# Optimization experiments

Measured on AMD Instinct MI355X. Metric: run time of the kernel, lower is better.

## Reference

```python
"""Hybrid parallel-mixer backbone for a diffusion / flow-matching generator over latent tokens.

Inputs:
  x     (BATCH, SEQ, D_MODEL)      noisy latent tokens on a (SEQ // GRID_W) x GRID_W grid
  c     (BATCH, D_MODEL)           per-sample conditioning vector (timestep + pooled condition)
  ctx   (BATCH, CTX_LEN, D_MODEL)  context tokens, run as an un-noised prefix through the same layers
  c_ctx (D_MODEL,)                 learned constant modulation vector for context tokens
  plus per-layer parameters stacked on a leading DEPTH axis.
Output:
  (BATCH, SEQ, D_MODEL) latent stream after DEPTH layers.

Each layer: half-step SwiGLU -> parallel token mixing (HGRN2 | RWKV-7 | 2-D neighbourhood
attention | windowed GQA with sink) from one combined input projection, each branch projected to
D_MODEL, merged by per-channel sigmoid gates, one output projection -> half-step SwiGLU.
Every sub-layer is adaLN modulated (shift, scale, gate). Context tokens read only context tokens;
latent tokens read all context tokens and latent tokens.
"""
import jax
import jax.numpy as jnp
from jax import lax

D_MODEL = 2048
BATCH = 1
SEQ = 8192
DEPTH = 2

GRID_W = 64
CTX_LEN = 256
EPS = 1e-6
D_FF = 5632
N_MOD = 9
N_BRANCH = 4
BR_W = 512

HG_HEADS = 4
HG_DK = 128
HG_DV = 128
HG_CHUNK = 64

RW_HEADS = 8
RW_HD = 64
RW_W = RW_HEADS * RW_HD
RW_DECAY_LORA = 64
RW_AAA_LORA = 64
RW_GN_EPS = 64e-5

NA_HEADS = 8
NA_HD = 64
NA_WIN_R = 8
NA_WIN_C = 16

WA_HEADS = 8
WA_KV_HEADS = 2
WA_HD = 64
WA_WINDOW = 128
WA_BLOCK = 128
ROPE_BASE = 10000.0

HG_SPLIT = (HG_HEADS * HG_DK,) * 3 + (HG_HEADS * HG_DV,) * 2
RW_SPLIT = (RW_W,) * 4 + (RW_DECAY_LORA,) * 2 + (RW_AAA_LORA,) * 2
NA_SPLIT = (NA_HEADS * NA_HD,) * 3
WA_SPLIT = (WA_HEADS * WA_HD, WA_KV_HEADS * WA_HD, WA_KV_HEADS * WA_HD)
RW_COLS = sum(RW_SPLIT)
MIX_SPLIT = (sum(HG_SPLIT), RW_COLS, sum(NA_SPLIT), sum(WA_SPLIT), N_BRANCH * D_MODEL)
P_TOTAL = sum(MIX_SPLIT)


def split_cols(t, widths):
    out, start = [], 0
    for w in widths:
        out.append(t[..., start:start + w])
        start += w
    return out


def rmsnorm(x, g):
    x32 = x.astype(jnp.float32)
    y = x32 * lax.rsqrt(jnp.mean(x32 * x32, axis=-1, keepdims=True) + EPS)
    return (y * g.astype(jnp.float32)).astype(x.dtype)


def modulate(x, g, shift, scale):
    return rmsnorm(x, g) * (1.0 + scale[:, None]) + shift[:, None]


def swiglu_half(x, g, shift, scale, gate, wi, wo):
    a, b = split_cols(modulate(x, g, shift, scale) @ wi, (D_FF, D_FF))
    return x + 0.5 * gate[:, None] * ((jax.nn.silu(a) * b) @ wo)


def rope_half(t, pos):
    n = t.shape[-1] // 2
    inv = ROPE_BASE ** (-jnp.arange(n, dtype=jnp.float32) / n)
    ang = pos.astype(jnp.float32)[:, None] * inv[None, :]
    cos, sin = jnp.cos(ang)[None, :, None, :], jnp.sin(ang)[None, :, None, :]
    t32 = t.astype(jnp.float32)
    t1, t2 = t32[..., :n], t32[..., n:]
    return jnp.concatenate([t1 * cos - t2 * sin, t1 * sin + t2 * cos], -1).astype(t.dtype)


def axial_rope(t, rows, cols):
    h = t.shape[-1] // 2
    return jnp.concatenate([rope_half(t[..., :h], rows), rope_half(t[..., h:], cols)], -1)


def context_attention(qc, kc, vc, sink):
    L = kc.shape[1]
    s = jnp.einsum('blkgd,bmkd->bkglm', qc, kc).astype(jnp.float32)
    if sink is not None:
        s_sink = jnp.broadcast_to(sink.astype(jnp.float32)[None, :, :, None, None], s.shape[:-1] + (1,))
        s = jnp.concatenate([s, s_sink], -1)
    p = jax.nn.softmax(s, axis=-1)[..., :L].astype(vc.dtype)
    return jnp.einsum('bkglm,bmkd->blkgd', p, vc)


def gla_chunk_scan(S0, q, logf, k, v, reverse):
    if reverse:
        q, logf, k, v = [jnp.flip(t, axis=1) for t in (q, logf, k, v)]
    B, T, H, K = q.shape
    V = v.shape[-1]
    n = T // HG_CHUNK

    def to_chunks(t):
        return t.reshape(B, n, HG_CHUNK, H, t.shape[-1]).transpose(1, 0, 3, 2, 4)

    lower = jnp.tril(jnp.ones((HG_CHUNK, HG_CHUNK), dtype=bool))[:, :, None]

    def step(S, inp):
        qc, gc, kc, vc = inp
        b = jnp.cumsum(gc, axis=2)
        diff = b[:, :, :, None, :] - b[:, :, None, :, :]
        dec = jnp.exp(jnp.where(lower, diff, -jnp.inf))
        att = jnp.einsum('bhtk,bhsk,bhtsk->bhts', qc, kc, dec)
        o = jnp.einsum('bhts,bhsv->bhtv', att, vc) + jnp.einsum('bhtk,bhkv->bhtv', qc * jnp.exp(b), S)
        b_end = b[:, :, -1]
        S = jnp.exp(b_end)[..., None] * S + jnp.einsum('bhsk,bhsv->bhkv', kc * jnp.exp(b_end[:, :, None] - b), vc)
        return S, o

    S, o = lax.scan(step, S0, tuple(to_chunks(t) for t in (q, logf, k, v)))
    o = o.transpose(1, 0, 3, 2, 4).reshape(B, T, H, V)
    if reverse:
        o = jnp.flip(o, axis=1)
    return S, o


def hgrn2_branch(u, uc, lb_logits, layer, norm_w, need_ctx):
    lbs = []
    for d in range(2):
        cum = jnp.cumsum(jax.nn.softmax(lb_logits[d].astype(jnp.float32), axis=0), axis=0)
        lbs.append(cum[layer] - cum[0])

    def prep(t):
        B, T = t.shape[:2]
        q, f_fw, f_bw, i, g = split_cols(t.astype(jnp.float32), HG_SPLIT)
        heads = lambda a: a.reshape(B, T, HG_HEADS, -1)
        gates = []
        for fr, lb in ((f_fw, lbs[0]), (f_bw, lbs[1])):
            f = lb + (1.0 - lb) * jax.nn.sigmoid(fr)
            gates.append((heads(jnp.log(f)), heads(1.0 - f)))
        return heads(q), heads(i), g, gates

    def finish(o, g, dtype):
        B, T = g.shape[:2]
        o = rmsnorm(o, norm_w.reshape(HG_HEADS, HG_DV)).reshape(B, T, -1)
        return (o * jax.nn.silu(g)).astype(dtype)

    q_l, i_l, g_l, gates_l = prep(u)
    q_c, i_c, g_c, gates_c = prep(uc)
    S0 = jnp.zeros((u.shape[0], HG_HEADS, HG_DK, HG_DV), jnp.float32)
    outs_l, outs_c = [], []
    for d, reverse in enumerate((False, True)):
        S_c, o_c = gla_chunk_scan(S0, q_c, gates_c[d][0], gates_c[d][1], i_c, reverse)
        _, o_l = gla_chunk_scan(S_c, q_l, gates_l[d][0], gates_l[d][1], i_l, reverse)
        outs_l.append(o_l)
        outs_c.append(o_c)
    y = finish(outs_l[0] + outs_l[1], g_l, u.dtype)
    yc = finish(outs_c[0] + outs_c[1], g_c, uc.dtype) if need_ctx else None
    return y, yc


def token_shift(u, taps):
    up = jnp.pad(u, ((0, 0), (1, 1), (0, 0)))
    return taps[0] * up[:, :-2] + taps[1] * up[:, 1:-1] + taps[2] * up[:, 2:]


def rwkv7_prep(t, taps, w0, w2, a0, a2, k_k, k_a):
    B, T = t.shape[:2]
    t = token_shift(t, taps).astype(jnp.float32)
    r, k, v, g, wd_f, wd_b, ad_f, ad_b = split_cols(t, RW_SPLIT)
    heads = lambda a: a.reshape(B, T, RW_HEADS, RW_HD)
    kk = heads(k * k_k)
    kk = kk * lax.rsqrt(jnp.sum(kk * kk, axis=-1, keepdims=True) + EPS)
    dirs = []
    for d, (wd, ad) in enumerate(((wd_f, ad_f), (wd_b, ad_b))):
        log_w = -jax.nn.softplus(-(w0[d] + jnp.tanh(wd) @ w2[d])) - 0.5
        a = jax.nn.sigmoid(a0[d] + ad @ a2[d])
        k_d = k * (1.0 + (a - 1.0) * k_a)
        dirs.append((heads(jnp.exp(-jnp.exp(log_w))), heads(a) * kk, heads(k_d)))
    return heads(r), kk, heads(v), jax.nn.sigmoid(g), dirs


def rwkv7_scan(S0, r, decay, kk, akk, v, kd, reverse):
    def step(S, inp):
        r_t, w_t, kk_t, akk_t, v_t, k_t = inp
        sk = jnp.einsum('bhvk,bhk->bhv', S, kk_t)
        S = S * w_t[:, :, None, :] - sk[..., None] * akk_t[:, :, None, :] + v_t[..., None] * k_t[:, :, None, :]
        return S, jnp.einsum('bhvk,bhk->bhv', S, r_t)

    xs = tuple(jnp.swapaxes(t, 0, 1) for t in (r, decay, kk, akk, v, kd))
    S, o = lax.scan(step, S0, xs, reverse=reverse)
    return S, jnp.swapaxes(o, 0, 1)


def rwkv7_finish(o, prep, r_k, ln_w, ln_b, dtype):
    r, kk, v, g, dirs = prep
    B, T = g.shape[:2]
    mu = jnp.mean(o, axis=-1, keepdims=True)
    var = jnp.mean(jnp.square(o - mu), axis=-1, keepdims=True)
    o = (o - mu) * lax.rsqrt(var + RW_GN_EPS) * ln_w.reshape(RW_HEADS, RW_HD) + ln_b.reshape(RW_HEADS, RW_HD)
    kd_sum = dirs[0][2] + dirs[1][2]
    bonus = jnp.sum(r * kd_sum * r_k, axis=-1, keepdims=True) * v
    return ((o + bonus).reshape(B, T, -1) * g).astype(dtype)


def rwkv7_branch(u, uc, taps, w0, w2, a0, a2, k_k, k_a, r_k, ln_w, ln_b, need_ctx):
    p_l = rwkv7_prep(u, taps, w0, w2, a0, a2, k_k, k_a)
    p_c = rwkv7_prep(uc, taps, w0, w2, a0, a2, k_k, k_a)
    S0 = jnp.zeros((u.shape[0], RW_HEADS, RW_HD, RW_HD), jnp.float32)
    outs_l, outs_c = [], []
    for d, reverse in enumerate((False, True)):
        dec_c, akk_c, kd_c = p_c[4][d]
        dec_l, akk_l, kd_l = p_l[4][d]
        S_c, o_c = rwkv7_scan(S0, p_c[0], dec_c, p_c[1], akk_c, p_c[2], kd_c, reverse)
        _, o_l = rwkv7_scan(S_c, p_l[0], dec_l, p_l[1], akk_l, p_l[2], kd_l, reverse)
        outs_l.append(o_l)
        outs_c.append(o_c)
    y = rwkv7_finish(outs_l[0] + outs_l[1], p_l, r_k, ln_w, ln_b, u.dtype)
    yc = rwkv7_finish(outs_c[0] + outs_c[1], p_c, r_k, ln_w, ln_b, uc.dtype) if need_ctx else None
    return y, yc


def neighborhood_attention(q, k, v, kc, vc, rpb):
    B, T, H, d = q.shape
    rows = T // GRID_W
    wr = min(NA_WIN_R, rows)
    wc = NA_WIN_C
    qg = q.reshape(B, rows, GRID_W, H, d)
    kg = k.reshape(B, rows, GRID_W, H, d)
    vg = v.reshape(B, rows, GRID_W, H, d)
    col = jnp.arange(GRID_W)
    col_idx = jnp.clip(col - wc // 2, 0, GRID_W - wc)[:, None] + jnp.arange(wc)[None, :]
    col_bias_idx = col_idx - col[:, None] + (NA_WIN_C - 1)

    def one_row(i):
        rs = jnp.clip(i - wr // 2, 0, rows - wr)
        row_bias_idx = rs + jnp.arange(wr) - i + (NA_WIN_R - 1)
        kr = lax.dynamic_slice_in_dim(kg, rs, wr, axis=1)[:, :, col_idx]
        vr = lax.dynamic_slice_in_dim(vg, rs, wr, axis=1)[:, :, col_idx]
        qi = lax.dynamic_index_in_dim(qg, i, axis=1, keepdims=False)
        bias = rpb[:, row_bias_idx[:, None, None], col_bias_idx[None]]
        s_loc = jnp.einsum('bjhd,bajchd->bhjac', qi, kr) + bias.transpose(0, 2, 1, 3)[None]
        s_ctx = jnp.einsum('bjhd,blhd->bhjl', qi, kc)
        s = jnp.concatenate([s_loc.reshape(B, H, GRID_W, wr * wc), s_ctx], -1).astype(jnp.float32)
        p = jax.nn.softmax(s, axis=-1).astype(v.dtype)
        p_loc = p[..., :wr * wc].reshape(B, H, GRID_W, wr, wc)
        return jnp.einsum('bhjac,bajchd->bjhd', p_loc, vr) + jnp.einsum('bhjl,blhd->bjhd', p[..., wr * wc:], vc)

    out = lax.map(one_row, jnp.arange(rows))
    return out.transpose(1, 0, 2, 3, 4).reshape(B, T, H, d)


def na_branch(u, uc, qn, kn, rpb, need_ctx):
    def qkv(t):
        B, T = t.shape[:2]
        q, k, v = [a.reshape(B, T, NA_HEADS, NA_HD) for a in split_cols(t, NA_SPLIT)]
        return rmsnorm(q, qn) * NA_HD ** -0.5, rmsnorm(k, kn), v

    q, k, v = qkv(u)
    qc, kc, vc = qkv(uc)
    B, T = u.shape[:2]
    y = neighborhood_attention(q, k, v, kc, vc, rpb).reshape(B, T, -1)
    yc = context_attention(qc[:, :, :, None], kc, vc, None).reshape(B, uc.shape[1], -1) if need_ctx else None
    return y, yc


def window_attention(q, k, v, kc, vc, sink):
    B, T, Hkv, G, d = q.shape
    nb = T // WA_BLOCK
    qb = q.reshape(B, nb, WA_BLOCK, Hkv, G, d)

    def band(t):
        tp = jnp.pad(t, ((0, 0), (WA_BLOCK, WA_BLOCK), (0, 0), (0, 0))).reshape(B, nb + 2, WA_BLOCK, Hkv, d)
        return jnp.concatenate([tp[:, :-2], tp[:, 1:-1], tp[:, 2:]], axis=2)

    kb, vb = band(k), band(v)
    blk = jnp.arange(nb)[:, None, None] * WA_BLOCK
    qpos = blk + jnp.arange(WA_BLOCK)[None, :, None]
    kpos = blk - WA_BLOCK + jnp.arange(3 * WA_BLOCK)[None, None, :]
    valid = (jnp.abs(qpos - kpos) <= WA_WINDOW) & (kpos >= 0) & (kpos < T)
    s_loc = jnp.einsum('bnqkgd,bnskd->bnkgqs', qb, kb).astype(jnp.float32)
    s_loc = jnp.where(valid[None, :, None, None], s_loc, -jnp.inf)
    s_ctx = jnp.einsum('bnqkgd,blkd->bnkgql', qb, kc).astype(jnp.float32)
    s_sink = jnp.broadcast_to(sink.astype(jnp.float32)[None, None, :, :, None, None], s_loc.shape[:-1] + (1,))
    p = jax.nn.softmax(jnp.concatenate([s_loc, s_ctx, s_sink], -1), axis=-1).astype(v.dtype)
    n_loc = 3 * WA_BLOCK
    L = kc.shape[1]
    o = (jnp.einsum('bnkgqs,bnskd->bnqkgd', p[..., :n_loc], vb)
         + jnp.einsum('bnkgql,blkd->bnqkgd', p[..., n_loc:n_loc + L], vc))
    return o.reshape(B, T, Hkv, G, d)


def wa_branch(u, uc, qn, kn, sink, need_ctx):
    G = WA_HEADS // WA_KV_HEADS

    def qkv(t):
        B, T = t.shape[:2]
        q, k, v = split_cols(t, WA_SPLIT)
        q = rmsnorm(q.reshape(B, T, WA_HEADS, WA_HD), qn) * WA_HD ** -0.5
        k = rmsnorm(k.reshape(B, T, WA_KV_HEADS, WA_HD), kn)
        return q, k, v.reshape(B, T, WA_KV_HEADS, WA_HD)

    q, k, v = qkv(u)
    qc, kc, vc = qkv(uc)
    B, T = u.shape[:2]
    pos = jnp.arange(T)
    rows, cols = pos // GRID_W, pos % GRID_W
    q = axial_rope(q, rows, cols)
    k = axial_rope(k, rows, cols)
    sink_g = sink.reshape(WA_KV_HEADS, G)
    y = window_attention(q.reshape(B, T, WA_KV_HEADS, G, WA_HD), k, v, kc, vc, sink_g).reshape(B, T, -1)
    yc = None
    if need_ctx:
        L = uc.shape[1]
        yc = context_attention(qc.reshape(B, L, WA_KV_HEADS, G, WA_HD), kc, vc, sink_g).reshape(B, L, -1)
    return y, yc


def merge_branches(ys, gate_logits, w_branch, w_out):
    B, T = gate_logits.shape[:2]
    yb = jnp.stack(ys, axis=2)
    proj = jnp.einsum('btnw,nwd->btnd', yb, w_branch)
    gates = jax.nn.sigmoid(gate_logits.reshape(B, T, N_BRANCH, D_MODEL))
    return jnp.sum(gates * proj, axis=2) @ w_out


def token_mixing(p, pc, layer, hg_lb, hg_norm, rw_shift, rw_w0, rw_w2, rw_a0, rw_a2, rw_kk, rw_ka, rw_rk,
                 rw_ln_w, rw_ln_b, na_qn, na_kn, na_rpb, wa_qn, wa_kn, wa_sink, w_branch, w_out, need_ctx):
    hg, rw, na, wa, gl = split_cols(p, MIX_SPLIT)
    hg_c, rw_c, na_c, wa_c, gl_c = split_cols(pc, MIX_SPLIT)
    y_a, yc_a = hgrn2_branch(hg, hg_c, hg_lb, layer, hg_norm, need_ctx)
    y_b, yc_b = rwkv7_branch(rw, rw_c, rw_shift, rw_w0, rw_w2, rw_a0, rw_a2, rw_kk, rw_ka, rw_rk,
                             rw_ln_w, rw_ln_b, need_ctx)
    y_c, yc_c = na_branch(na, na_c, na_qn, na_kn, na_rpb, need_ctx)
    y_d, yc_d = wa_branch(wa, wa_c, wa_qn, wa_kn, wa_sink, need_ctx)
    y = merge_branches((y_a, y_b, y_c, y_d), gl, w_branch, w_out)
    yc = merge_branches((yc_a, yc_b, yc_c, yc_d), gl_c, w_branch, w_out) if need_ctx else None
    return y, yc


def setup_inputs(seed: int = 0) -> dict:
    key = jax.random.key(seed)
    ks = iter(jax.random.split(key, 40))
    nrm = lambda shape, s=1.0: s * jax.random.normal(next(ks), shape, jnp.float32)
    L, D = DEPTH, D_MODEL
    shift_base = jnp.array([0.25, 0.5, 0.25], dtype=jnp.float32)[None, :, None]
    return {
        'x': nrm((BATCH, SEQ, D)),
        'c': nrm((BATCH, D)),
        'ctx': nrm((BATCH, CTX_LEN, D)),
        'c_ctx': nrm((D,)),
        'ada_w': nrm((L, D, N_MOD * D), D ** -0.5),
        'ada_b': nrm((L, N_MOD * D), 0.02),
        'norm_ffn1': 1.0 + nrm((L, D), 0.1),
        'norm_mix': 1.0 + nrm((L, D), 0.1),
        'norm_ffn2': 1.0 + nrm((L, D), 0.1),
        'ffn1_wi': nrm((L, D, 2 * D_FF), D ** -0.5),
        'ffn1_wo': nrm((L, D_FF, D), D_FF ** -0.5),
        'ffn2_wi': nrm((L, D, 2 * D_FF), D ** -0.5),
        'ffn2_wo': nrm((L, D_FF, D), D_FF ** -0.5),
        'w_in': nrm((L, D, P_TOTAL), D ** -0.5),
        'hg_lb': nrm((2, L, HG_HEADS * HG_DK)),
        'hg_norm': 1.0 + nrm((L, HG_HEADS * HG_DV), 0.1),
        'rw_shift': shift_base + nrm((L, 3, RW_COLS), 0.05),
        'rw_w0': nrm((L, 2, RW_W), 0.5),
        'rw_w2': nrm((L, 2, RW_DECAY_LORA, RW_W), RW_DECAY_LORA ** -0.5),
        'rw_a0': nrm((L, 2, RW_W), 0.5),
        'rw_a2': nrm((L, 2, RW_AAA_LORA, RW_W), RW_AAA_LORA ** -0.5),
        'rw_kk': 0.85 + nrm((L, RW_W), 0.05),
        'rw_ka': 1.0 + nrm((L, RW_W), 0.05),
        'rw_rk': nrm((L, RW_HEADS, RW_HD), 0.1),
        'rw_ln_w': 1.0 + nrm((L, RW_W), 0.1),
        'rw_ln_b': nrm((L, RW_W), 0.02),
        'na_qn': 1.0 + nrm((L, NA_HD), 0.1),
        'na_kn': 1.0 + nrm((L, NA_HD), 0.1),
        'na_rpb': nrm((L, NA_HEADS, 2 * NA_WIN_R - 1, 2 * NA_WIN_C - 1), 0.1),
        'wa_qn': 1.0 + nrm((L, WA_HD), 0.1),
        'wa_kn': 1.0 + nrm((L, WA_HD), 0.1),
        'wa_sink': nrm((L, WA_HEADS)),
        'w_branch': nrm((L, N_BRANCH, BR_W, D), BR_W ** -0.5),
        'w_out': nrm((L, D, D), D ** -0.5),
    }


def reference(x, c, ctx, c_ctx, ada_w, ada_b, norm_ffn1, norm_mix, norm_ffn2, ffn1_wi, ffn1_wo, ffn2_wi,
              ffn2_wo, w_in, hg_lb, hg_norm, rw_shift, rw_w0, rw_w2, rw_a0, rw_a2, rw_kk, rw_ka, rw_rk,
              rw_ln_w, rw_ln_b, na_qn, na_kn, na_rpb, wa_qn, wa_kn, wa_sink, w_branch, w_out):
    xc = ctx
    mod_splits = (D_MODEL,) * N_MOD
    for l in range(DEPTH):
        need_ctx = l < DEPTH - 1
        m = split_cols(jax.nn.silu(c) @ ada_w[l] + ada_b[l], mod_splits)
        mc = split_cols((jax.nn.silu(c_ctx) @ ada_w[l] + ada_b[l])[None], mod_splits)
        x = swiglu_half(x, norm_ffn1[l], m[0], m[1], m[2], ffn1_wi[l], ffn1_wo[l])
        xc = swiglu_half(xc, norm_ffn1[l], mc[0], mc[1], mc[2], ffn1_wi[l], ffn1_wo[l])
        p = modulate(x, norm_mix[l], m[3], m[4]) @ w_in[l]
        pc = modulate(xc, norm_mix[l], mc[3], mc[4]) @ w_in[l]
        y, yc = token_mixing(p, pc, l, hg_lb, hg_norm[l], rw_shift[l], rw_w0[l], rw_w2[l], rw_a0[l], rw_a2[l],
                             rw_kk[l], rw_ka[l], rw_rk[l], rw_ln_w[l], rw_ln_b[l], na_qn[l], na_kn[l], na_rpb[l],
                             wa_qn[l], wa_kn[l], wa_sink[l], w_branch[l], w_out[l], need_ctx)
        x = x + m[5][:, None] * y
        x = swiglu_half(x, norm_ffn2[l], m[6], m[7], m[8], ffn2_wi[l], ffn2_wo[l])
        if need_ctx:
            xc = xc + mc[5][:, None] * yc
            xc = swiglu_half(xc, norm_ffn2[l], mc[6], mc[7], mc[8], ffn2_wi[l], ffn2_wo[l])
    return x
```

## Files before the change

### kernel.hip

```cpp
#include <hip/hip_runtime.h>
#include <cstdio>
#include <cstdint>

#ifndef PROBE_MODE
#define PROBE_MODE 0
#endif
#ifndef MK_ONE_LAUNCH
#define MK_ONE_LAUNCH 1
#endif

#define LAS __attribute__((address_space(3)))
#define GAS __attribute__((address_space(1)))
typedef unsigned short bf16_t;
typedef short bf16x8 __attribute__((ext_vector_type(8)));
typedef float f32x4 __attribute__((ext_vector_type(4)));
typedef float f32x2 __attribute__((ext_vector_type(2)));
typedef unsigned u32x4 __attribute__((ext_vector_type(4)));
typedef unsigned u32x2 __attribute__((ext_vector_type(2)));

constexpr int D = 2048, SEQ = 8192, CTX = 256, MT = SEQ + CTX, DEPTH = 2, DFF = 5632, NMOD = 9, MODW = NMOD * D;
constexpr int GRID_W = 64;
constexpr int PTOT = 15360, P32W = 4864, PAW = 2304, GLW = 8192;
constexpr int HG_OFF = 0, RW_OFF = 2560, RWC = 2304;
constexpr int NCH = MT / 64;
constexpr int NWAVES = 8, NT = 512;
constexpr float EPS = 1e-6f, RW_GN_EPS = 64e-5f;

constexpr size_t MiB = 1u << 20;
constexpr size_t OFF_CTL = 0, CTL_BYTES = 1 * MiB;
constexpr size_t OFF_W2T = 512 * 1024;
constexpr size_t OFF_MOD = 1 * MiB;
constexpr size_t OFF_MODP = 2 * MiB;
constexpr size_t OFF_WI1 = 11 * MiB, OFF_WO1 = 55 * MiB, OFF_WIN = 77 * MiB, OFF_WBR = 137 * MiB, OFF_WOUT = 145 * MiB, OFF_WI2 = 153 * MiB, OFF_WO2 = 197 * MiB;
constexpr size_t OFF_X = 219 * MiB;
constexpr size_t OFF_H = 285 * MiB;
constexpr size_t OFF_G = 318 * MiB;
constexpr size_t OFF_P32 = 409 * MiB;
constexpr size_t OFF_PA = 566 * MiB;
constexpr size_t OFF_GL = 604 * MiB;
constexpr size_t OFF_HGL = 736 * MiB;
constexpr size_t OFF_HGD = 802 * MiB;
constexpr size_t OFF_SCN = 803 * MiB;
constexpr size_t OFF_VV = 968 * MiB;
constexpr size_t OFF_GS = 985 * MiB;
constexpr size_t OFF_RO = 1002 * MiB;
constexpr size_t OFF_YB = 1035 * MiB;
constexpr size_t OFF_VTN = 1068 * MiB;
constexpr size_t OFF_VTW = 1077 * MiB;
constexpr size_t OFF_PB = 1080 * MiB;
constexpr size_t OFF_MREF = OFF_PB + 65536;
constexpr size_t OFF_SPT = 1081 * MiB;
constexpr size_t OFF_BON = 1114 * MiB;
constexpr size_t OFF_RO2 = 1115 * MiB;
constexpr size_t OFF_KTN = OFF_MODP;
constexpr size_t OFF_KTW = 1148 * MiB;
constexpr size_t WS_END = 1151 * MiB;
constexpr int RW_NCK = MT / 16;
constexpr size_t OFF_RWMG = OFF_G, RWMG_REC = 8192 + 2048;
constexpr size_t OFF_RWH = OFF_SCN, RWH_REC = 16384;
static_assert(16 * (size_t)RW_NCK * RWMG_REC <= 91 * MiB && 16 * (size_t)RW_NCK * RWH_REC <= 165 * MiB, "rwkv chunk records fit their regions");
constexpr int KSPLIT = 32;

constexpr int LDS_BYTES = 147456;
constexpr int RING_BYTES = 131072;
constexpr int MISC_OFF = RING_BYTES + 320;

__device__ __forceinline__ float bf2f(unsigned b) { return __uint_as_float(b << 16); }
__device__ __forceinline__ unsigned f2bf(float f) { unsigned u = __float_as_uint(f); return (u + 0x7fffu + ((u >> 16) & 1u)) >> 16; }
__device__ __forceinline__ unsigned pk2(float lo, float hi) { return f2bf(lo) | (f2bf(hi) << 16); }
__device__ __forceinline__ float wave_sum(float v) {
#pragma unroll
    for (int o = 1; o < 64; o <<= 1) v += __shfl_xor(v, o);
    return v;
}
__device__ __forceinline__ float wave_max(float v) {
#pragma unroll
    for (int o = 1; o < 64; o <<= 1) v = fmaxf(v, __shfl_xor(v, o));
    return v;
}
__device__ __forceinline__ float sigmoidf_(float x) { return 1.0f / (1.0f + expf(-x)); }
__device__ __forceinline__ float siluf_(float x) { return x / (1.0f + expf(-x)); }
typedef float f32x16 __attribute__((ext_vector_type(16)));
#define MFMA32(a, b, c) __builtin_amdgcn_mfma_f32_32x32x16_bf16((a), (b), (c), 0, 0, 0)
#define KOFF(reg) (((reg) & 3) + 8 * ((reg) >> 2))
#define MFMA16(a, b, c) __builtin_amdgcn_mfma_f32_16x16x32_bf16((a), (b), (c), 0, 0, 0)
#define LDS_WAIT() asm volatile("s_waitcnt lgkmcnt(0)" ::: "memory")

__device__ __forceinline__ int seq_row(int d, int j) { return d == 0 ? (j < CTX ? SEQ + j : j - CTX) : (MT - 1 - j); }
__device__ __forceinline__ int row_seq(int d, int r) { return d == 0 ? (r >= SEQ ? r - SEQ : r + CTX) : (MT - 1 - r); }

#define XB_TMO      128
#define XB_XCNT(j)  (256  + 64 * (j))
#define XB_XSUB(j)  (1280 + 64 * (j))
#define XB_XGEN(j)  (2304 + 64 * (j))
#define XB_TOP      3328
#define XB_TOPGEN   3392
#define XCD_BAR_WORDS 3456
#define XB_SPIN_CAP (1u << 18)
__device__ __forceinline__ unsigned xb_ld(unsigned* p)              { return __hip_atomic_load(p, __ATOMIC_RELAXED, __HIP_MEMORY_SCOPE_AGENT); }
__device__ __forceinline__ unsigned xb_add(unsigned* p, unsigned v) { return __hip_atomic_fetch_add(p, v, __ATOMIC_RELAXED, __HIP_MEMORY_SCOPE_AGENT); }
__device__ __forceinline__ unsigned xb_xcc_id() { return (unsigned)__builtin_amdgcn_s_getreg((3 << 11) | 20) & 0xFu; }
#define XB_SPIN(cond, bar) do { unsigned _sp = 0; while (cond) { __builtin_amdgcn_s_sleep(1); \
    if ((++_sp & 255u) == 0u) { if (xb_ld(&(bar)[XB_TMO])) break; if (_sp > XB_SPIN_CAP) { atomicAdd(&(bar)[XB_TMO], 1u); break; } } } } while (0)
struct XcdBarrier { unsigned* bar; unsigned x; volatile LAS unsigned* st; };
__device__ __forceinline__ XcdBarrier xcd_barrier_post(unsigned* bar, volatile LAS unsigned* st) {
    XcdBarrier b; b.bar = bar; b.x = xb_xcc_id(); b.st = st;
    if (threadIdx.x == 0) (void)xb_add(&bar[XB_XCNT(b.x)], 1u);
    return b;
}
__device__ __forceinline__ void xcd_barrier_complete(unsigned* bar, unsigned x, unsigned& nloc, unsigned& nx) {
    const unsigned G = gridDim.x * gridDim.y * gridDim.z;
    unsigned sum, cnt, mine, sp = 0u;
    for (;;) {
        sum = 0u; cnt = 0u; mine = 0u;
#pragma unroll
        for (unsigned j = 0; j < 16; ++j) { const unsigned c = xb_ld(&bar[XB_XCNT(j)]); sum += c; cnt += (c > 0u) ? 1u : 0u; mine = (j == x) ? c : mine; }
        if (sum == G) break;
        __builtin_amdgcn_s_sleep(1);
        if ((++sp & 255u) == 0u) { if (xb_ld(&bar[XB_TMO])) break; if (sp > XB_SPIN_CAP) { atomicAdd(&bar[XB_TMO], 1u); break; } }
    }
    nloc = mine > 0u ? mine : 1u; nx = cnt > 0u ? cnt : 1u;
}
__device__ __forceinline__ void xcd_barrier(const XcdBarrier& b) {
    asm volatile("s_waitcnt vmcnt(0)" ::: "memory");
    __syncthreads();
    if (threadIdx.x == 0) {
        unsigned* bar = b.bar;
        __builtin_amdgcn_s_waitcnt(0);
        unsigned nloc = b.st[0], nx = b.st[1];
        if (nloc == 0u) { xcd_barrier_complete(bar, b.x, nloc, nx); b.st[0] = nloc; b.st[1] = nx; }
        const unsigned old = xb_add(&bar[XB_XSUB(b.x)], 1u);
        const unsigned gen = old / nloc;
        if (old + 1u == (gen + 1u) * nloc) {
            __builtin_amdgcn_fence(__ATOMIC_RELEASE, "agent");
            asm volatile("s_waitcnt vmcnt(0)" ::: "memory");
            const unsigned og = xb_add(&bar[XB_TOP], 1u);
            const unsigned tg = og / nx;
            if (og + 1u == (tg + 1u) * nx) xb_add(&bar[XB_TOPGEN], 1u);
            else XB_SPIN(xb_ld(&bar[XB_TOPGEN]) == tg, bar);
            __builtin_amdgcn_fence(__ATOMIC_ACQUIRE, "agent");
            xb_add(&bar[XB_XGEN(b.x)], 1u);
            asm volatile("s_waitcnt vmcnt(0)" ::: "memory");
        } else {
            XB_SPIN(xb_ld(&bar[XB_XGEN(b.x)]) == gen, bar);
            __builtin_amdgcn_fence(__ATOMIC_ACQUIRE, "agent");
            asm volatile("s_waitcnt vmcnt(0)" ::: "memory");
        }
    }
    __syncthreads();
}

namespace pg8 {
constexpr int BM = 256, BK = 64, HALF = 128, HTB = HALF * BK * 2, STAGE_BYTES = 8 * HTB, NXCD = 8, WGM = 8;
__host__ __device__ __forceinline__ int lds_byte(int r, int c) { const int st = (r >> 4) * 2 + (c >> 5), rr = r & 15, cc = c & 31, ob = rr * 64 + cc * 2; return st * 1024 + (ob ^ (((ob >> 9) & 1) << 5)); }
__host__ __device__ __forceinline__ void stage_rc(int b, int& R, int& C) { const int st = b / 1024, sb = b % 1024, swz = sb ^ (((sb >> 9) & 1) << 5); R = (st >> 1) * 16 + swz / 64; C = (st & 1) * 32 + (swz % 64) / 2; }
__host__ __device__ __forceinline__ int perm32(int rho) { const int n = rho >> 4, i = rho & 15; return 8 * (i >> 2) + 4 * n + (i & 3); }
struct Unit { int pm, pn, ks; };
struct Gemm { const bf16_t* A; const bf16_t* Bt; int a_div; size_t a_gstride; };
struct StaticOrder {
    int nM, nN, nwg, G, c;
    __host__ __device__ void init(int M, int N, int G_, int c_) { nM = M / BM; nN = N / BM; nwg = nM * nN; G = G_; c = c_; }
    __host__ __device__ bool next(int i, Unit& u) const {
        const long L = (long)i * G + c; if (L >= nwg) return false;
        int wgid = (int)L; { const int q = nwg / NXCD, r = nwg % NXCD, xcd = wgid % NXCD, off = wgid / NXCD; wgid = (xcd < r ? xcd * (q + 1) : r * (q + 1) + (xcd - r) * q) + off; }
        const int nig = WGM * nN, gid = wgid / nig, fm = gid * WGM, gsz = (nM - fm) < WGM ? (nM - fm) : WGM;
        u.pm = fm + ((wgid % nig) % gsz); u.pn = (wgid % nig) / gsz; u.ks = 0; return true;
    }
};
struct SplitOrder {
    int pm, nN, KS, G, c;
    __host__ __device__ bool next(int i, Unit& u) const { const int L = i * G + c; if (L >= nN * KS) return false; u.pm = pm; u.pn = L / KS; u.ks = L % KS; return true; }
};
__device__ __forceinline__ unsigned cvt_pk_bf16(float lo, float hi) { unsigned r; asm volatile("v_cvt_pk_bf16_f32 %0, %1, %2" : "=v"(r) : "v"(lo), "v"(hi)); return r; }

template <class Epi, bool ALIGN_EPI, bool SP2, class Sched, int KE, int LDA, int LDB, int KSS>
__device__ __forceinline__ void gemm_phase(LAS unsigned char* lds, const Gemm g, const Sched& S, const Epi& E, const int tid) {
    const int wid = __builtin_amdgcn_readfirstlane(tid >> 6), lane = tid & 63, wr = wid >> 2, wc = wid & 3, fr = lane & 15, fq = lane >> 4;
    constexpr int nt = KE / BK;
    unsigned voffA[2], voffB[2];
#pragma unroll
    for (int i = 0; i < 2; ++i) { int R, C; stage_rc(tid * 16 + i * 8192, R, C); const int Rb = Epi::PERM ? ((R & ~31) + perm32(R & 31)) : R;
        voffA[i] = (unsigned)(R * LDA + C) * 2u; voffB[i] = (unsigned)(Rb * LDB + C) * 2u; }
    const size_t kstep = (size_t)(BK * 2);
    constexpr size_t hstepA = (size_t)HALF * LDA * 2, hstepB = (size_t)HALF * LDB * 2;
    const unsigned ldsw = (unsigned)wid * 1024u;
    const int aoff = lds_byte(wr * 64 + fr, fq * 8), boff = lds_byte(wc * 32 + fr, fq * 8);
#define PG8_SA(b, h) (((b) * 2 + (h)) * HTB)
#define PG8_SB(b, h) ((4 + (b) * 2 + (h)) * HTB)
#define PG8_STAGE(bufoff, gbase, voff) do { _Pragma("unroll") for (int _i = 0; _i < 2; ++_i) \
        __builtin_amdgcn_global_load_lds((const unsigned*)((const char*)(gbase) + (voff)[_i]), (LAS unsigned*)(lds + (bufoff) + ldsw + _i * 8192), 16, 0, 0); } while (0)
#define PG8_LDA(dst, b, h) do { _Pragma("unroll") for (int m = 0; m < 4; ++m) _Pragma("unroll") for (int k = 0; k < 2; ++k) dst[m][k] = *(const LAS bf16x8*)(lds + PG8_SA(b, h) + aoff + m * 2048 + k * 1024); } while (0)
#define PG8_LDB(dst, b, h) do { _Pragma("unroll") for (int n = 0; n < 2; ++n) _Pragma("unroll") for (int k = 0; k < 2; ++k) dst[n][k] = *(const LAS bf16x8*)(lds + PG8_SB(b, h) + boff + n * 2048 + k * 1024); } while (0)
#define PG8_MMA(ai, bj, At, Bt) do { __builtin_amdgcn_s_setprio(1); _Pragma("unroll") for (int m = 0; m < 4; ++m) _Pragma("unroll") for (int n = 0; n < 2; ++n) _Pragma("unroll") for (int k = 0; k < 2; ++k) \
        acc[ai][bj][m][n] = __builtin_amdgcn_mfma_f32_16x16x32_bf16(Bt[n][k], At[m][k], acc[ai][bj][m][n], 0, 0, 0); __builtin_amdgcn_s_setprio(0); } while (0)
#define PG8_WAIT_V(n) asm volatile("s_waitcnt vmcnt(" #n ")" ::: "memory")
#define PG8_WAIT_L(n) asm volatile("s_waitcnt lgkmcnt(" #n ")" ::: "memory")
#define PG8_BAR __builtin_amdgcn_s_barrier()
#define PG8_SCHED __builtin_amdgcn_sched_barrier(0)
#define PG8_ABASE(u) ((const char*)g.A + ((size_t)((u).pn / g.a_div) * g.a_gstride) * 2 + (size_t)(u).pm * 2 * hstepA + (size_t)(u).ks * KSS * 2)
#define PG8_BBASE(u) ((const char*)g.Bt + (size_t)(u).pn * 2 * hstepB + (size_t)(u).ks * KSS * 2)
    Unit cur, nxt; int ui = 0;
    if (!S.next(0, cur)) return;
    f32x4 acc[2][2][4][2];
#pragma unroll
    for (int a = 0; a < 2; ++a)
#pragma unroll
        for (int b = 0; b < 2; ++b)
#pragma unroll
            for (int m = 0; m < 4; ++m)
#pragma unroll
                for (int n = 0; n < 2; ++n) acc[a][b][m][n] = (f32x4){0.f, 0.f, 0.f, 0.f};
    bf16x8 At[4][2], B0[2][2], B1[2][2];
    const char* cA = PG8_ABASE(cur); const char* cB = PG8_BBASE(cur);
    if constexpr (SP2) {
        PG8_STAGE(PG8_SB(0, 0), cB, voffB); PG8_STAGE(PG8_SB(0, 1), cB + hstepB, voffB); PG8_STAGE(PG8_SA(0, 0), cA, voffA); PG8_STAGE(PG8_SA(0, 1), cA + hstepA, voffA);
        if (wr == 1) PG8_BAR;
        PG8_WAIT_V(2); PG8_BAR;
        PG8_STAGE(PG8_SB(1, 0), cB + kstep, voffB); PG8_STAGE(PG8_SA(1, 0), cA + kstep, voffA); PG8_STAGE(PG8_SB(1, 1), cB + hstepB + kstep, voffB);
        PG8_WAIT_V(6); PG8_BAR;
    } else {
        PG8_STAGE(PG8_SB(0, 0), cB, voffB); PG8_STAGE(PG8_SA(0, 0), cA, voffA); PG8_STAGE(PG8_SB(0, 1), cB + hstepB, voffB); PG8_STAGE(PG8_SA(0, 1), cA + hstepA, voffA);
        if (wr == 1) PG8_BAR;
        PG8_WAIT_V(4); PG8_BAR;
        PG8_STAGE(PG8_SB(1, 0), cB + kstep, voffB); PG8_STAGE(PG8_SA(1, 0), cA + kstep, voffA); PG8_STAGE(PG8_SB(1, 1), cB + hstepB + kstep, voffB);
        PG8_WAIT_V(6); PG8_BAR;
    }
    for (;;) {
        const bool has_next = S.next(ui + 1, nxt);
        const char* nA = has_next ? PG8_ABASE(nxt) : cA; const char* nB = has_next ? PG8_BBASE(nxt) : cB;
#pragma unroll 1
        for (int t = 0; t < nt; t += 2) {
            const bool last = (t == nt - 2);
            const char* a1 = cA + (size_t)(t + 1) * kstep;
            const char* a2 = last ? nA : cA + (size_t)(t + 2) * kstep; const char* b2 = last ? nB : cB + (size_t)(t + 2) * kstep;
            const char* a3 = a2 + kstep; const char* b3 = b2 + kstep;
            if constexpr (SP2) {
            PG8_LDB(B0, 0, 0); PG8_LDB(B1, 0, 1); PG8_SCHED; PG8_LDA(At, 0, 0); PG8_STAGE(PG8_SA(1, 1), a1 + hstepA, voffA);
            PG8_WAIT_V(8); PG8_WAIT_L(0); PG8_BAR; PG8_MMA(0, 0, At, B0); PG8_MMA(0, 1, At, B1); PG8_BAR; PG8_SCHED;
            PG8_LDA(At, 0, 1); PG8_STAGE(PG8_SB(0, 0), b2, voffB); PG8_STAGE(PG8_SB(0, 1), b2 + hstepB, voffB); PG8_STAGE(PG8_SA(0, 0), a2, voffA);
            PG8_WAIT_V(8); PG8_WAIT_L(0); PG8_BAR; PG8_MMA(1, 0, At, B0); PG8_MMA(1, 1, At, B1); PG8_BAR; PG8_SCHED;
            PG8_LDB(B0, 1, 0); PG8_LDB(B1, 1, 1); PG8_SCHED; PG8_LDA(At, 1, 0); PG8_STAGE(PG8_SA(0, 1), a2 + hstepA, voffA);
            PG8_WAIT_V(8); PG8_WAIT_L(0); PG8_BAR; PG8_MMA(0, 0, At, B0); PG8_MMA(0, 1, At, B1); PG8_BAR; PG8_SCHED;
            PG8_LDA(At, 1, 1); PG8_STAGE(PG8_SB(1, 0), b3, voffB); PG8_STAGE(PG8_SB(1, 1), b3 + hstepB, voffB); PG8_STAGE(PG8_SA(1, 0), a3, voffA);
            PG8_WAIT_V(8); PG8_WAIT_L(0); PG8_BAR; PG8_MMA(1, 0, At, B0); PG8_MMA(1, 1, At, B1); PG8_BAR; PG8_SCHED;
            } else {
            PG8_LDB(B0, 0, 0); PG8_SCHED; PG8_LDA(At, 0, 0); PG8_STAGE(PG8_SA(1, 1), a1 + hstepA, voffA);
            PG8_WAIT_L(8); PG8_BAR; PG8_WAIT_L(0); PG8_MMA(0, 0, At, B0); PG8_BAR; PG8_SCHED;
            PG8_LDB(B1, 0, 1); PG8_STAGE(PG8_SB(0, 0), b2, voffB);
            PG8_BAR; PG8_WAIT_L(0); PG8_MMA(0, 1, At, B1); PG8_BAR;
            PG8_LDA(At, 0, 1); PG8_STAGE(PG8_SA(0, 0), a2, voffA);
            PG8_BAR; PG8_WAIT_L(0); PG8_MMA(1, 0, At, B0); PG8_BAR; PG8_SCHED;
            PG8_STAGE(PG8_SB(0, 1), b2 + hstepB, voffB);
            PG8_WAIT_V(6); PG8_BAR; PG8_MMA(1, 1, At, B1); PG8_BAR;
            PG8_LDB(B0, 1, 0); PG8_SCHED; PG8_LDA(At, 1, 0); PG8_STAGE(PG8_SA(0, 1), a2 + hstepA, voffA);
            PG8_WAIT_L(8); PG8_BAR; PG8_WAIT_L(0); PG8_MMA(0, 0, At, B0); PG8_BAR; PG8_SCHED;
            PG8_LDB(B1, 1, 1); PG8_STAGE(PG8_SB(1, 0), b3, voffB);
            PG8_BAR; PG8_WAIT_L(0); PG8_MMA(0, 1, At, B1); PG8_BAR;
            PG8_LDA(At, 1, 1); PG8_STAGE(PG8_SA(1, 0), a3, voffA);
            PG8_BAR; PG8_WAIT_L(0); PG8_MMA(1, 0, At, B0); PG8_BAR; PG8_SCHED;
            PG8_STAGE(PG8_SB(1, 1), b3 + hstepB, voffB);
            PG8_WAIT_V(6); PG8_BAR; PG8_MMA(1, 1, At, B1); PG8_BAR;
            }
        }
        if constexpr (ALIGN_EPI) { if (wr == 0) PG8_BAR; }
        { int fr2 = fr, fq2 = fq; asm volatile("" : "+v"(fr2), "+v"(fq2));
          E(acc, cur, wr, wc, fr2, fq2); }
        if (!has_next) break;
#pragma unroll
        for (int a = 0; a < 2; ++a)
#pragma unroll
            for (int b = 0; b < 2; ++b)
#pragma unroll
                for (int m = 0; m < 4; ++m)
#pragma unroll
                    for (int n = 0; n < 2; ++n) acc[a][b][m][n] = (f32x4){0.f, 0.f, 0.f, 0.f};
        cur = nxt; cA = nA; cB = nB; ++ui;
        if constexpr (ALIGN_EPI) { if (wr == 1) PG8_BAR; }
    }
    PG8_WAIT_V(0);
    if constexpr (!ALIGN_EPI) { if (wr == 0) PG8_BAR; }
    PG8_BAR;
#undef PG8_SA
#undef PG8_SB
#undef PG8_STAGE
#undef PG8_LDA
#undef PG8_LDB
#undef PG8_MMA
#undef PG8_WAIT_V
#undef PG8_WAIT_L
#undef PG8_BAR
#undef PG8_SCHED
#undef PG8_ABASE
#undef PG8_BBASE
}

struct EpiSwiGLU {
    static constexpr bool PERM = true;
    bf16_t* O;
    __device__ __forceinline__ void operator()(const f32x4 (&acc)[2][2][4][2], const Unit& u, int wr, int wc, int fr, int fq) const {
        const int row0 = u.pm * BM + wr * 64 + fr, col0 = u.pn * HALF + wc * 32 + 8 * fq;
#pragma unroll
        for (int ai = 0; ai < 2; ++ai)
#pragma unroll
            for (int m = 0; m < 4; ++m) {
                bf16_t* rowp = O + (size_t)(row0 + ai * HALF + m * 16) * DFF + col0;
                float o[8];
#pragma unroll
                for (int n = 0; n < 2; ++n)
#pragma unroll
                    for (int j = 0; j < 4; ++j) { const float a = acc[ai][0][m][n][j], b = acc[ai][1][m][n][j]; o[n * 4 + j] = a / (1.0f + __expf(-a)) * b; }
                u32x4 w; w.x = cvt_pk_bf16(o[0], o[1]); w.y = cvt_pk_bf16(o[2], o[3]); w.z = cvt_pk_bf16(o[4], o[5]); w.w = cvt_pk_bf16(o[6], o[7]);
                *(u32x4*)rowp = w;
            }
    }
};
template <bool HALFGATE> struct EpiResid {
    static constexpr bool PERM = false;
    float* X; const float* gate_lat; const float* gate_ctx; float* out; const float* base;
    __device__ __forceinline__ void operator()(const f32x4 (&acc)[2][2][4][2], const Unit& u, int wr, int wc, int fr, int fq) const {
        const int row0 = u.pm * BM + wr * 64 + fr, col0 = u.pn * BM + wc * 32 + 4 * fq;
        const float* gp = (u.pm * BM >= SEQ) ? gate_ctx : gate_lat;
#pragma unroll
        for (int bj = 0; bj < 2; ++bj)
#pragma unroll
            for (int n = 0; n < 2; ++n) {
                const f32x4 gv = *(const f32x4*)(gp + col0 + bj * HALF + n * 16) * (HALFGATE ? 0.5f : 1.0f);
#pragma unroll
                for (int ai = 0; ai < 2; ++ai)
#pragma unroll
                    for (int m = 0; m < 4; ++m) {
                        const int row = row0 + ai * HALF + m * 16;
                        float* p = X + (size_t)row * D + col0 + bj * HALF + n * 16;
                        const f32x4 v = *(const f32x4*)(base + (size_t)row * D + col0 + bj * HALF + n * 16) + gv * acc[ai][bj][m][n];
                        *(f32x4*)p = v;
                        if (out != nullptr && row < SEQ) *(f32x4*)(out + (size_t)row * D + col0 + bj * HALF + n * 16) = v;
                    }
            }
    }
};
template <bool HALFGATE> struct EpiPart {
    static constexpr bool PERM = false;
    float* PART; const float* gate_ctx;
    __device__ __forceinline__ void operator()(const f32x4 (&acc)[2][2][4][2], const Unit& u, int wr, int wc, int fr, int fq) const {
        const int row0 = wr * 64 + fr, col0 = u.pn * BM + wc * 32 + 4 * fq;
        f32x4 gv[2][2];
#pragma unroll
        for (int bj = 0; bj < 2; ++bj)
#pragma unroll
            for (int n = 0; n < 2; ++n) gv[bj][n] = *(const f32x4*)(gate_ctx + col0 + bj * HALF + n * 16) * (HALFGATE ? 0.5f : 1.0f);
#pragma unroll
        for (int ai = 0; ai < 2; ++ai)
#pragma unroll
            for (int m = 0; m < 4; ++m) {
                float* rowp = PART + ((size_t)u.ks * BM + row0 + ai * HALF + m * 16) * D + col0;
#pragma unroll
                for (int bj = 0; bj < 2; ++bj)
#pragma unroll
                    for (int n = 0; n < 2; ++n) *(f32x4*)(rowp + bj * HALF + n * 16) = gv[bj][n] * acc[ai][bj][m][n];
            }
    }
};
struct EpiWin {
    static constexpr bool PERM = true;
    float* P32; bf16_t* PA; bf16_t* GL; long pn_off;
    __device__ __forceinline__ void operator()(const f32x4 (&acc)[2][2][4][2], const Unit& u0, int wr, int wc, int fr, int fq) const {
        Unit u; u.pm = u0.pm; u.pn = u0.pn + (int)pn_off;
        const int row0 = u.pm * BM + wr * 64 + fr, cin = wc * 32 + 8 * fq;
        if (u.pn < 19) {
#pragma unroll
            for (int ai = 0; ai < 2; ++ai)
#pragma unroll
                for (int m = 0; m < 4; ++m) { float* rowp = P32 + (size_t)(row0 + ai * HALF + m * 16) * P32W + u.pn * BM + cin;
#pragma unroll
                    for (int bj = 0; bj < 2; ++bj) { *(f32x4*)(rowp + bj * HALF) = acc[ai][bj][m][0]; *(f32x4*)(rowp + bj * HALF + 4) = acc[ai][bj][m][1]; } }
        } else {
            bf16_t* base; int ld, colt;
            if (u.pn < 28) { base = PA; ld = PAW; colt = (u.pn - 19) * BM; } else { base = GL; ld = GLW; colt = (u.pn - 28) * BM; }
#pragma unroll
            for (int ai = 0; ai < 2; ++ai)
#pragma unroll
                for (int m = 0; m < 4; ++m) { bf16_t* rowp = base + (size_t)(row0 + ai * HALF + m * 16) * ld + colt + cin;
#pragma unroll
                    for (int bj = 0; bj < 2; ++bj) { const f32x4 v0 = acc[ai][bj][m][0], v1 = acc[ai][bj][m][1];
                        u32x4 w; w.x = cvt_pk_bf16(v0[0], v0[1]); w.y = cvt_pk_bf16(v0[2], v0[3]); w.z = cvt_pk_bf16(v1[0], v1[1]); w.w = cvt_pk_bf16(v1[2], v1[3]);
                        *(u32x4*)(rowp + bj * HALF) = w; } }
        }
    }
};
struct EpiMerge {
    static constexpr bool PERM = true;
    const bf16_t* GL; bf16_t* PROJ;
    __device__ __forceinline__ void operator()(const f32x4 (&acc)[2][2][4][2], const Unit& u, int wr, int wc, int fr, int fq) const {
        const int row0 = u.pm * BM + wr * 64 + fr, col0 = u.pn * BM + wc * 32 + 8 * fq;
#pragma unroll
        for (int ai = 0; ai < 2; ++ai)
#pragma unroll
            for (int m = 0; m < 4; ++m) { const size_t ro = (size_t)(row0 + ai * HALF + m * 16) * GLW + col0;
#pragma unroll
                for (int bj = 0; bj < 2; ++bj) {
                    const u32x4 gw = *(const u32x4*)(GL + ro + bj * HALF);
                    const f32x4 v0 = acc[ai][bj][m][0], v1 = acc[ai][bj][m][1];
                    float o[8];
                    o[0] = v0[0] / (1.0f + __expf(-bf2f(gw.x & 0xffffu))); o[1] = v0[1] / (1.0f + __expf(-bf2f(gw.x >> 16)));
                    o[2] = v0[2] / (1.0f + __expf(-bf2f(gw.y & 0xffffu))); o[3] = v0[3] / (1.0f + __expf(-bf2f(gw.y >> 16)));
                    o[4] = v1[0] / (1.0f + __expf(-bf2f(gw.z & 0xffffu))); o[5] = v1[1] / (1.0f + __expf(-bf2f(gw.z >> 16)));
                    o[6] = v1[2] / (1.0f + __expf(-bf2f(gw.w & 0xffffu))); o[7] = v1[3] / (1.0f + __expf(-bf2f(gw.w >> 16)));
                    u32x4 w; w.x = cvt_pk_bf16(o[0], o[1]); w.y = cvt_pk_bf16(o[2], o[3]); w.z = cvt_pk_bf16(o[4], o[5]); w.w = cvt_pk_bf16(o[6], o[7]);
                    *(u32x4*)(PROJ + ro + bj * HALF) = w; } }
    }
};
}

enum { I_X = 0, I_C, I_CTX, I_CCTX, I_ADAW, I_ADAB, I_NF1, I_NMIX, I_NF2, I_F1WI, I_F1WO, I_F2WI, I_F2WO, I_WIN, I_HGLB, I_HGNORM, I_RWSHIFT, I_RWW0, I_RWW2, I_RWA0, I_RWA2,
       I_RWKK, I_RWKA, I_RWRK, I_RWLNW, I_RWLNB, I_NAQN, I_NAKN, I_NARPB, I_WAQN, I_WAKN, I_WASINK, I_WBR, I_WOUT, N_IN };
struct Args { const float* in[N_IN]; float* out; unsigned char* ws; int ph_lo, ph_hi; };
struct Ctx {
    LAS unsigned char* lds;
    int tid, lane, wave, bid, G;
    const Args __attribute__((address_space(4)))* ka; float* out; unsigned char* ws;
};
#define WSP(T, off) ((T*)(C.ws + (off)))
__device__ __forceinline__ void relaunder(Ctx& C) {
    int t = C.tid, b = C.bid, g = C.G;
    asm volatile("" : "+v"(t), "+v"(b), "+v"(g));
    C.tid = t; C.lane = t & 63; C.wave = __builtin_amdgcn_readfirstlane(t >> 6); C.bid = __builtin_amdgcn_readfirstlane(b); C.G = __builtin_amdgcn_readfirstlane(g);
}

__device__ __forceinline__ void transpose_item(const float* W, int K, int N, bf16_t* WT, int mode, LAS float* scr, int item, int lane) {
    const int nblk = N / 32, kb = item / nblk, nb = item % nblk, k0 = 64 * kb, n0 = 32 * nb;
    int drow0 = n0;
    if (mode == 1) { const int half = n0 / DFF, j0 = n0 % DFF; drow0 = 256 * (j0 / 128) + 128 * half + (j0 % 128); }
#pragma unroll 8
    for (int i = 0; i < 32; ++i) { const int kk = 2 * i + (lane >> 5); scr[kk * 33 + (lane & 31)] = W[(size_t)(k0 + kk) * N + n0 + (lane & 31)]; }
    LDS_WAIT(); asm volatile("" ::: "memory");
    const int c = lane & 7;
#pragma unroll
    for (int j = 0; j < 4; ++j) { const int n = (lane >> 3) + 8 * j; const LAS float* s = scr + (8 * c) * 33 + n;
        u32x4 o; o.x = pk2(s[0 * 33], s[1 * 33]); o.y = pk2(s[2 * 33], s[3 * 33]); o.z = pk2(s[4 * 33], s[5 * 33]); o.w = pk2(s[6 * 33], s[7 * 33]);
        *(u32x4*)(WT + (size_t)(drow0 + n) * K + k0 + 8 * c) = o; }
    LDS_WAIT(); asm volatile("" ::: "memory");
}
__device__ __forceinline__ void phase_convert(Ctx& C, int l, int mask, int b0, int nbk) {
    LAS float* scr = (LAS float*)(C.lds + C.wave * 16384);
    const int gw = b0 * NWAVES + C.wave, NGW = nbk * NWAVES;
    constexpr int I_WI = (D / 64) * (2 * DFF / 32), I_WO = (DFF / 64) * (D / 32), I_IN = (D / 64) * (PTOT / 32), I_BR = (512 / 64) * (D / 32), I_OUT = (D / 64) * (D / 32);
    constexpr int NITEMS = 2 * I_WI + 2 * I_WO + I_IN + 4 * I_BR + I_OUT;
    for (int it = gw; it < NITEMS; it += NGW) {
        int r = it;
        if (r < I_WI) { if (mask & 1) transpose_item(C.ka->in[I_F1WI] + (size_t)l * D * 2 * DFF, D, 2 * DFF, WSP(bf16_t, OFF_WI1), 1, scr, r, C.lane); continue; } r -= I_WI;
        if (r < I_WI) { if (mask & 2) transpose_item(C.ka->in[I_F2WI] + (size_t)l * D * 2 * DFF, D, 2 * DFF, WSP(bf16_t, OFF_WI2), 1, scr, r, C.lane); continue; } r -= I_WI;
        if (r < I_WO) { if (mask & 4) transpose_item(C.ka->in[I_F1WO] + (size_t)l * DFF * D, DFF, D, WSP(bf16_t, OFF_WO1), 0, scr, r, C.lane); continue; } r -= I_WO;
        if (r < I_WO) { if (mask & 8) transpose_item(C.ka->in[I_F2WO] + (size_t)l * DFF * D, DFF, D, WSP(bf16_t, OFF_WO2), 0, scr, r, C.lane); continue; } r -= I_WO;
        if (r < I_IN) { if (mask & 16) transpose_item(C.ka->in[I_WIN] + (size_t)l * D * PTOT, D, PTOT, WSP(bf16_t, OFF_WIN), 0, scr, r, C.lane); continue; } r -= I_IN;
        if (r < 4 * I_BR) { const int g = r / I_BR; if (mask & 32) transpose_item(C.ka->in[I_WBR] + ((size_t)l * 4 + g) * 512 * D, 512, D, WSP(bf16_t, OFF_WBR) + (size_t)g * D * 512, 0, scr, r % I_BR, C.lane); continue; } r -= 4 * I_BR;
        if (mask & 64) transpose_item(C.ka->in[I_WOUT] + (size_t)l * D * D, D, D, WSP(bf16_t, OFF_WOUT), 0, scr, r, C.lane);
    }
    if (!(mask & 64)) return;
    bf16_t* W2T = WSP(bf16_t, OFF_W2T);
    for (int idx = b0 * NT + C.tid; idx < 2 * 2 * 512 * 8; idx += nbk * NT) {
        const int k8 = idx & 7, col = (idx >> 3) & 511, m = (idx >> 12) & 1, d = idx >> 13;
        const float* src = (m == 0 ? C.ka->in[I_RWW2] : C.ka->in[I_RWA2]) + ((size_t)(l * 2 + d) * 64 + 8 * k8) * 512 + col;
        u32x4 w; w.x = pk2(src[0], src[512]); w.y = pk2(src[1024], src[1536]); w.z = pk2(src[2048], src[2560]); w.w = pk2(src[3072], src[3584]);
        *(u32x4*)(W2T + ((size_t)((d * 2 + m) * 512 + col) * 64 + 8 * k8)) = w;
    }
}

__device__ __forceinline__ void phase_ada_partial(Ctx& C) {
    float* modp = WSP(float, OFF_MODP);
    for (int u = C.bid; u < DEPTH * 9 * KSPLIT; u += C.G) {
        const int l = u / (9 * KSPLIT), rem = u % (9 * KSPLIT), cg = rem / KSPLIT, ks = rem % KSPLIT;
        const int col = cg * 2048 + C.tid * 4;
        const float* W = C.ka->in[I_ADAW] + (size_t)l * D * MODW;
        f32x4 a0 = {0.f, 0.f, 0.f, 0.f}, a1 = {0.f, 0.f, 0.f, 0.f};
#pragma unroll 16
        for (int i = ks * 64; i < ks * 64 + 64; ++i) {
            const float c0 = C.ka->in[I_C][i], c1 = C.ka->in[I_CCTX][i];
            const float s0 = siluf_(c0), s1 = siluf_(c1);
            const f32x4 w = *(const f32x4*)(W + (size_t)i * MODW + col);
            a0 += w * s0; a1 += w * s1;
        }
        *(f32x4*)(modp + ((size_t)(l * KSPLIT + ks) * 2 + 0) * MODW + col) = a0;
        *(f32x4*)(modp + ((size_t)(l * KSPLIT + ks) * 2 + 1) * MODW + col) = a1;
    }
}
__device__ __forceinline__ void phase_ada_reduce(Ctx& C) {
    const float* modp = WSP(float, OFF_MODP); float* mod = WSP(float, OFF_MOD);
    for (int e = C.bid * NT + C.tid; e < DEPTH * 2 * MODW; e += C.G * NT) {
        const int l = e / (2 * MODW), s = (e / MODW) % 2, j = e % MODW;
        float a = C.ka->in[I_ADAB][(size_t)l * MODW + j];
        for (int ks = 0; ks < KSPLIT; ++ks) a += modp[((size_t)(l * KSPLIT + ks) * 2 + s) * MODW + j];
        mod[e] = a;
    }
}
__device__ __forceinline__ const float* mod_ptr(Ctx& C, int l, int s, int idx) { return WSP(float, OFF_MOD) + ((size_t)(l * 2 + s) * NMOD + idx) * D; }

__device__ __forceinline__ void phase_norm(Ctx& C, int l, const float* gw  , int shift_idx, int nparts, int rows, int src) {
    const int gwv = C.bid * NWAVES + C.wave, NGW = C.G * NWAVES;
    float* X = WSP(float, OFF_X); bf16_t* H = WSP(bf16_t, OFF_H); const float* PART = WSP(float, OFF_P32);
    for (int r = gwv; r < rows; r += NGW) {
        const int s = r >= SEQ ? 1 : 0;
        const float* sh = mod_ptr(C, l, s, shift_idx); const float* sc = mod_ptr(C, l, s, shift_idx + 1);
        f32x4* xr = (f32x4*)(X + (size_t)r * D) + C.lane;
        const f32x4* xin = (src == 0 || (src == 2 && s == 0)) ? (const f32x4*)xr : (s == 0 ? (const f32x4*)(C.ka->in[I_X] + (size_t)r * D) + C.lane : (const f32x4*)(C.ka->in[I_CTX] + (size_t)(r - SEQ) * D) + C.lane);
        f32x4 v[8]; float ss = 0.f;
#pragma unroll
        for (int j = 0; j < 8; ++j) v[j] = xin[64 * j];
        if (s == 1 && nparts > 0) {
            for (int ks = 0; ks < nparts; ++ks) {
                const f32x4* pr = (const f32x4*)(PART + ((size_t)ks * 256 + (r - SEQ)) * D) + C.lane;
#pragma unroll
                for (int j = 0; j < 8; ++j) v[j] += pr[64 * j];
            }
#pragma unroll
            for (int j = 0; j < 8; ++j) xr[64 * j] = v[j];
        }
#pragma unroll
        for (int j = 0; j < 8; ++j) ss += (v[j].x * v[j].x + v[j].y * v[j].y) + (v[j].z * v[j].z + v[j].w * v[j].w);
        const float rstd = rsqrtf(wave_sum(ss) * (1.0f / D) + EPS);
        u32x2* o8 = (u32x2*)(H + (size_t)r * D) + C.lane;
#pragma unroll
        for (int j = 0; j < 8; ++j) {
            const int c = (64 * j + C.lane) * 4;
            const f32x4 g4 = *(const f32x4*)(gw + c), s4 = *(const f32x4*)(sc + c), h4 = *(const f32x4*)(sh + c);
            const f32x4 y = (v[j] * rstd) * g4 * (s4 + 1.0f) + h4;
            u32x2 w; w.x = pk2(y.x, y.y); w.y = pk2(y.z, y.w); o8[64 * j] = w;
        }
    }
}

__device__ __forceinline__ float xrow_sum(float x) {
    auto s = __builtin_amdgcn_permlane16_swap(__float_as_uint(x), __float_as_uint(x), false, false);
    x = __uint_as_float(s[0]) + __uint_as_float(s[1]);
    auto t = __builtin_amdgcn_permlane32_swap(__float_as_uint(x), __float_as_uint(x), false, false);
    return __uint_as_float(t[0]) + __uint_as_float(t[1]);
}
template <int CTRL> __device__ __forceinline__ float dppf(float x) { return __builtin_bit_cast(float, __builtin_amdgcn_mov_dpp(__builtin_bit_cast(int, x), CTRL, 0xf, 0xf, true)); }
__device__ __forceinline__ float row16_sum(float x) { x += dppf<0xB1>(x); x += dppf<0x4E>(x); x += dppf<0x124>(x); x += dppf<0x128>(x); return x; }
__device__ __forceinline__ float wave_sum_fast(float x) { return xrow_sum(row16_sum(x)); }
#define WAVE_LDS_FENCE() asm volatile("s_waitcnt lgkmcnt(0)" ::: "memory")
__device__ __forceinline__ void phase_rw_prep(Ctx& C, int l, int b0, int nb) {
    constexpr int TB = 16;
    const float* P = WSP(float, OFF_P32); float* VV = WSP(float, OFF_VV); float* GS = WSP(float, OFF_GS); float* RO = WSP(float, OFF_RO); float* BON = WSP(float, OFF_BON);
    LAS float* lin = (LAS float*)C.lds;
    LAS unsigned char* wl = C.lds + 16384 + C.wave * 14592;
    LAS unsigned char* RA = wl; LAS float* MAT = (LAS float*)(wl + 10496);
    const float* taps = C.ka->in[I_RWSHIFT] + (size_t)l * 3 * RWC;
    const int c = C.tid, h = c >> 6, e = c & 63, lane = C.lane;
    const float kkw = C.ka->in[I_RWKK][l * 512 + c], kaw = C.ka->in[I_RWKA][l * 512 + c], rkw = C.ka->in[I_RWRK][l * 512 + c];
    for (int unit = b0; unit < 2 * RW_NCK; unit += nb) {
        const int grp = unit >> 1, d = unit & 1;
        const int r0 = grp * TB;
        const bool hp0 = (r0 != 0 && r0 != SEQ), hnl = (r0 + TB != SEQ && r0 + TB != MT);
        __syncthreads();
        { int c_ = C.tid; asm volatile("" : "+v"(c_)); const int c = c_;
        if (c < 128) {
            const int col = 2048 + (c < 64 ? d * 64 + c : 128 + d * 64 + (c - 64));
            const float t0 = taps[col], t1 = taps[RWC + col], t2 = taps[2 * RWC + col];
            const float* pc = P + (size_t)r0 * P32W + RW_OFF + col;
            float prev = hp0 ? pc[-(long)P32W] : 0.f, cur = pc[0];
#pragma unroll
            for (int t = 0; t < TB; ++t) {
                const float nxt = (t + 1 < TB || hnl) ? pc[(size_t)(t + 1) * P32W] : 0.f;
                const float v = t0 * prev + t1 * cur + t2 * nxt;
                *(LAS bf16_t*)((LAS unsigned char*)lin + ((c >> 6) * 16 + t) * 144 + 2 * (c & 63)) = (bf16_t)f2bf(c < 64 ? 1.0f - 2.0f * __builtin_amdgcn_rcpf(1.0f + __expf(2.0f * v)) : v);
                prev = cur; cur = nxt;
            }
        }
        if (d == 0) {
            const int col = 3 * 512 + c;
            const float t0 = taps[col], t1 = taps[RWC + col], t2 = taps[2 * RWC + col];
            const float* pc = P + (size_t)r0 * P32W + RW_OFF + col;
            float prev = hp0 ? pc[-(long)P32W] : 0.f, cur = pc[0];
#pragma unroll
            for (int t = 0; t < TB; ++t) {
                const float nxt = (t + 1 < TB || hnl) ? pc[(size_t)(t + 1) * P32W] : 0.f;
                const float v = t0 * prev + t1 * cur + t2 * nxt;
                GS[(size_t)(r0 + t) * 512 + c] = __builtin_amdgcn_rcpf(1.0f + __expf(-v));
                prev = cur; cur = nxt;
            }
        }
        }
        __syncthreads();
        {
            int ln_ = C.lane; asm volatile("" : "+v"(ln_));
            const int lane = ln_, e = ln_, c = h * 64 + ln_;
            float xr[TB], xk[TB], xv[TB], kkn[TB];
#pragma unroll
            for (int q = 0; q < 3; ++q) {
                const int col = q * 512 + c;
                const float t0 = taps[col], t1 = taps[RWC + col], t2 = taps[2 * RWC + col];
                const float* pc = P + (size_t)r0 * P32W + RW_OFF + col;
                float prev = hp0 ? pc[-(long)P32W] : 0.f, cur = pc[0];
#pragma unroll
                for (int t = 0; t < TB; ++t) {
                    const float nxt = (t + 1 < TB || hnl) ? pc[(size_t)(t + 1) * P32W] : 0.f;
                    const float v = t0 * prev + t1 * cur + t2 * nxt;
                    if (q == 0) xr[t] = v; else if (q == 1) xk[t] = v; else { xv[t] = v; if (d == 0) VV[(size_t)(r0 + t) * 512 + c] = v; }
                    prev = cur; cur = nxt;
                }
            }
#pragma unroll
            for (int t = 0; t < TB; ++t) { const float kk0 = xk[t] * kkw; kkn[t] = kk0 * rsqrtf(wave_sum_fast(kk0 * kk0) + EPS); }
            __builtin_amdgcn_sched_barrier(0);
            float At[TB], Rt[TB], Vs[TB];
            unsigned Btp[TB / 2], Ktp[TB / 2];
            float gam;
            {
                float z[TB], az[TB];
                {
                    const bf16_t* W2T = WSP(bf16_t, OFF_W2T);
                    LAS float* ZB = (LAS float*)RA;
                    const int tl = lane & 15, q4 = lane >> 4;
#pragma unroll
                    for (int m = 0; m < 2; ++m) {
                        bf16x8 af[2];
#pragma unroll
                        for (int s2 = 0; s2 < 2; ++s2) af[s2] = *(const LAS bf16x8*)((LAS unsigned char*)lin + (m * 16 + tl) * 144 + s2 * 64 + q4 * 16);
#pragma unroll
                        for (int nt4 = 0; nt4 < 4; ++nt4) {
                            const bf16_t* bp = W2T + ((size_t)((d * 2 + m) * 512 + h * 64 + 16 * nt4 + tl) * 64 + 8 * q4);
                            f32x4 a4 = {0.f, 0.f, 0.f, 0.f};
#pragma unroll
                            for (int s2 = 0; s2 < 2; ++s2) a4 = MFMA16(af[s2], *(const bf16x8*)(bp + 32 * s2), a4);
#pragma unroll
                            for (int reg = 0; reg < 4; ++reg) ZB[(m * 16 + 4 * q4 + reg) * 64 + 16 * nt4 + tl] = a4[reg];
                        }
                    }
                    WAVE_LDS_FENCE();
                    const float zb = C.ka->in[I_RWW0][(l * 2 + d) * 512 + c], ab = C.ka->in[I_RWA0][(l * 2 + d) * 512 + c];
#pragma unroll
                    for (int t = 0; t < TB; ++t) { z[t] = zb + ZB[t * 64 + e]; az[t] = ab + ZB[(16 + t) * 64 + e]; }
                    WAVE_LDS_FENCE();
                }
                float g = 1.0f, btp = 0.f, ktp = 0.f;
#pragma unroll
                for (int i = 0; i < TB; ++i) {
                    const int t = d ? TB - 1 - i : i;
                    const float y = -z[t]; const float sp = fmaxf(y, 0.f) + __logf(1.0f + __expf(-fabsf(y)));
                    const float decay = __expf(-__expf(-sp - 0.5f));
                    const float a = __builtin_amdgcn_rcpf(1.0f + __expf(-az[t]));
                    const float kd = xk[t] * (1.0f + (a - 1.0f) * kaw);
                    { const float bsum = wave_sum_fast(xr[t] * kd * rkw);
                      if (lane == 0) BON[((size_t)d * MT + r0 + t) * 8 + h] = bsum; }
                    const float gm1 = g; g *= decay; const float ig = __builtin_amdgcn_rcpf(g);
                    const float at = -kkn[t] * gm1, bt = a * kkn[t] * ig, kt = kd * ig, rt = xr[t] * g;
                    At[i] = at; Rt[i] = rt; Vs[i] = xv[t];
                    *(LAS bf16_t*)(RA + 0 * 2304 + i * 144 + 2 * e) = (bf16_t)pg8::cvt_pk_bf16(at, at); *(LAS bf16_t*)(RA + 1 * 2304 + i * 144 + 2 * e) = (bf16_t)pg8::cvt_pk_bf16(bt, bt);
                    *(LAS bf16_t*)(RA + 2 * 2304 + i * 144 + 2 * e) = (bf16_t)pg8::cvt_pk_bf16(kt, kt); *(LAS bf16_t*)(RA + 3 * 2304 + i * 144 + 2 * e) = (bf16_t)pg8::cvt_pk_bf16(rt, rt);
                    if (i & 1) { Btp[i >> 1] = pg8::cvt_pk_bf16(btp, bt); Ktp[i >> 1] = pg8::cvt_pk_bf16(ktp, kt); } else { btp = bt; ktp = kt; }
                }
                gam = g;
            }
            __builtin_amdgcn_sched_barrier(0);
            WAVE_LDS_FENCE();
            {
                const int jl = lane & 15, q = lane >> 4;
                bf16x8 fa[2], fb[2], fk[2], fr[2];
#pragma unroll
                for (int s2 = 0; s2 < 2; ++s2) {
                    fa[s2] = *(const LAS bf16x8*)(RA + 0 * 2304 + jl * 144 + s2 * 64 + q * 16); fb[s2] = *(const LAS bf16x8*)(RA + 1 * 2304 + jl * 144 + s2 * 64 + q * 16);
                    fk[s2] = *(const LAS bf16x8*)(RA + 2 * 2304 + jl * 144 + s2 * 64 + q * 16); fr[s2] = *(const LAS bf16x8*)(RA + 3 * 2304 + jl * 144 + s2 * 64 + q * 16);
                }
                f32x4 gAL = {0.f, 0.f, 0.f, 0.f}, gBL = gAL, gP = gAL, gQ = gAL;
#pragma unroll
                for (int s2 = 0; s2 < 2; ++s2) { gAL = MFMA16(fa[s2], fb[s2], gAL); gBL = MFMA16(fa[s2], fk[s2], gBL); gP = MFMA16(fr[s2], fb[s2], gP); gQ = MFMA16(fr[s2], fk[s2], gQ); }
#pragma unroll
                for (int reg = 0; reg < 4; ++reg) { const int i = 4 * q + reg;
                    MAT[0 * 256 + i * 16 + jl] = jl < i ? gAL[reg] : 0.f; MAT[1 * 256 + i * 16 + jl] = jl < i ? gBL[reg] : 0.f;
                    MAT[2 * 256 + i * 16 + jl] = jl <= i ? gP[reg] : 0.f; MAT[3 * 256 + i * 16 + jl] = jl <= i ? gQ[reg] : 0.f; }
            }
            WAVE_LDS_FENCE();
            __builtin_amdgcn_sched_barrier(0);
            {
                u32x4 w0, w1;
                w0.x = Btp[0]; w0.y = Btp[1]; w0.z = Btp[2]; w0.w = Btp[3]; w1.x = Btp[4]; w1.y = Btp[5]; w1.z = Btp[6]; w1.w = Btp[7];
                *(LAS u32x4*)(RA + 0 * 2048 + e * 32) = w0; *(LAS u32x4*)(RA + 0 * 2048 + e * 32 + 16) = w1;
                w0.x = Ktp[0]; w0.y = Ktp[1]; w0.z = Ktp[2]; w0.w = Ktp[3]; w1.x = Ktp[4]; w1.y = Ktp[5]; w1.z = Ktp[6]; w1.w = Ktp[7];
                *(LAS u32x4*)(RA + 1 * 2048 + e * 32) = w0; *(LAS u32x4*)(RA + 1 * 2048 + e * 32 + 16) = w1;
#pragma unroll
                for (int i2 = 0; i2 < 4; ++i2) { w0[i2] = pg8::cvt_pk_bf16(Vs[2 * i2], Vs[2 * i2 + 1]); w1[i2] = pg8::cvt_pk_bf16(Vs[8 + 2 * i2], Vs[8 + 2 * i2 + 1]); }
                *(LAS u32x4*)(RA + 2 * 2048 + e * 32) = w0; *(LAS u32x4*)(RA + 2 * 2048 + e * 32 + 16) = w1;
                *(LAS float*)(RA + 10240 + 4 * e) = gam;
            }
            __builtin_amdgcn_sched_barrier(0);
            float Gv[TB];
            {
                float X1[TB];
#pragma unroll
                for (int i = 0; i < TB; ++i) {
                    __builtin_amdgcn_sched_barrier(0);
                    float al[16];
#pragma unroll
                    for (int g4 = 0; g4 < 4; ++g4) { const f32x4 u = *(const LAS f32x4*)(MAT + 0 * 256 + i * 16 + 4 * g4); al[4 * g4] = u.x; al[4 * g4 + 1] = u.y; al[4 * g4 + 2] = u.z; al[4 * g4 + 3] = u.w; }
                    float x1 = At[i];
#pragma unroll
                    for (int m = 0; m < TB; ++m) if (m < i) x1 = __builtin_fmaf(al[m], X1[m], x1);
                    X1[i] = x1;
                }
#pragma unroll
                for (int i = 0; i < TB; ++i) {
                    __builtin_amdgcn_sched_barrier(0);
                    float pm[16];
#pragma unroll
                    for (int g4 = 0; g4 < 4; ++g4) { const f32x4 u = *(const LAS f32x4*)(MAT + 2 * 256 + i * 16 + 4 * g4); pm[4 * g4] = u.x; pm[4 * g4 + 1] = u.y; pm[4 * g4 + 2] = u.z; pm[4 * g4 + 3] = u.w; }
                    float gv = Rt[i];
#pragma unroll
                    for (int m = 0; m < TB; ++m) if (m <= i) gv = __builtin_fmaf(pm[m], X1[m], gv);
                    Gv[i] = gv;
                }
                u32x4 w0, w1;
#pragma unroll
                for (int i2 = 0; i2 < 4; ++i2) { w0[i2] = pg8::cvt_pk_bf16(X1[2 * i2], X1[2 * i2 + 1]); w1[i2] = pg8::cvt_pk_bf16(X1[8 + 2 * i2], X1[8 + 2 * i2 + 1]); }
                *(LAS u32x4*)(RA + 3 * 2048 + e * 32) = w0; *(LAS u32x4*)(RA + 3 * 2048 + e * 32 + 16) = w1;
            }
            __builtin_amdgcn_sched_barrier(0);
            {
                float X2[TB];
#pragma unroll
                for (int i = 0; i < TB; ++i) {
                    __builtin_amdgcn_sched_barrier(0);
                    float al[16], bl[16];
#pragma unroll
                    for (int g4 = 0; g4 < 4; ++g4) { const f32x4 u = *(const LAS f32x4*)(MAT + 0 * 256 + i * 16 + 4 * g4), v = *(const LAS f32x4*)(MAT + 1 * 256 + i * 16 + 4 * g4);
                        al[4 * g4] = u.x; al[4 * g4 + 1] = u.y; al[4 * g4 + 2] = u.z; al[4 * g4 + 3] = u.w; bl[4 * g4] = v.x; bl[4 * g4 + 1] = v.y; bl[4 * g4 + 2] = v.z; bl[4 * g4 + 3] = v.w; }
                    float x2 = 0.f;
#pragma unroll
                    for (int m = 0; m < TB; ++m) if (m < i) { x2 = __builtin_fmaf(bl[m], Vs[m], x2); x2 = __builtin_fmaf(al[m], X2[m], x2); }
                    X2[i] = x2;
                }
#pragma unroll
                for (int i = 0; i < TB; ++i) {
                    __builtin_amdgcn_sched_barrier(0);
                    float pm[16], qm[16];
#pragma unroll
                    for (int g4 = 0; g4 < 4; ++g4) { const f32x4 u = *(const LAS f32x4*)(MAT + 2 * 256 + i * 16 + 4 * g4), v = *(const LAS f32x4*)(MAT + 3 * 256 + i * 16 + 4 * g4);
                        pm[4 * g4] = u.x; pm[4 * g4 + 1] = u.y; pm[4 * g4 + 2] = u.z; pm[4 * g4 + 3] = u.w; qm[4 * g4] = v.x; qm[4 * g4 + 1] = v.y; qm[4 * g4 + 2] = v.z; qm[4 * g4 + 3] = v.w; }
                    float o0 = 0.f;
#pragma unroll
                    for (int m = 0; m < TB; ++m) if (m <= i) { o0 = __builtin_fmaf(pm[m], X2[m], o0); o0 = __builtin_fmaf(qm[m], Vs[m], o0); }
                    RO[((size_t)d * MT + r0 + (d ? TB - 1 - i : i)) * 512 + c] = o0;
                }
                u32x4 w0, w1;
#pragma unroll
                for (int i2 = 0; i2 < 4; ++i2) { w0[i2] = pg8::cvt_pk_bf16(X2[2 * i2], X2[2 * i2 + 1]); w1[i2] = pg8::cvt_pk_bf16(X2[8 + 2 * i2], X2[8 + 2 * i2 + 1]); }
                *(LAS u32x4*)(RA + 4 * 2048 + e * 32) = w0; *(LAS u32x4*)(RA + 4 * 2048 + e * 32 + 16) = w1;
            }
            WAVE_LDS_FENCE();
            __builtin_amdgcn_sched_barrier(0);
            {
                LAS bf16_t* GI = (LAS bf16_t*)MAT;
                const int sg = e >> 5, jp = 4 * ((e >> 4) & 1) + (e & 3), qg = (e & 15) >> 2;
#pragma unroll
                for (int i = 0; i < TB; ++i) GI[(sg * 64 + qg * 16 + i) * 8 + jp] = (bf16_t)f2bf(Gv[i]);
            }
            __builtin_amdgcn_sched_barrier(0);
            const int seqc = d == 0 ? (grp + 16) % RW_NCK : RW_NCK - 1 - grp;
            const size_t rec = (size_t)(d * 8 + h) * RW_NCK + seqc;
            {
                const int r = lane & 31, hh = lane >> 5;
                bf16x8 fBT[2], fKT[2], fVT[2], fW1[2], fU0[2];
#pragma unroll
                for (int blk = 0; blk < 2; ++blk) {
                    fBT[blk] = *(const LAS bf16x8*)(RA + 0 * 2048 + (32 * blk + r) * 32 + hh * 16); fKT[blk] = *(const LAS bf16x8*)(RA + 1 * 2048 + (32 * blk + r) * 32 + hh * 16);
                    fVT[blk] = *(const LAS bf16x8*)(RA + 2 * 2048 + (32 * blk + r) * 32 + hh * 16); fW1[blk] = *(const LAS bf16x8*)(RA + 3 * 2048 + (32 * blk + r) * 32 + hh * 16);
                    fU0[blk] = *(const LAS bf16x8*)(RA + 4 * 2048 + (32 * blk + r) * 32 + hh * 16);
                }
                float gk[2][16];
#pragma unroll
                for (int mb = 0; mb < 2; ++mb)
#pragma unroll
                    for (int reg = 0; reg < 16; ++reg) gk[mb][reg] = *(const LAS float*)(RA + 10240 + 4 * (32 * mb + KOFF(reg) + 4 * hh));
                WAVE_LDS_FENCE();
                float* Hrec = (float*)(C.ws + OFF_RWH + rec * RWH_REC);
                LAS bf16_t* MI = (LAS bf16_t*)RA;
#pragma unroll
                for (int mb = 0; mb < 2; ++mb)
#pragma unroll
                    for (int nbk = 0; nbk < 2; ++nbk) {
                        f32x16 aM, aH;
#pragma unroll
                        for (int i = 0; i < 16; ++i) { aM[i] = 0.f; aH[i] = 0.f; }
                        aM = MFMA32(fBT[mb], fW1[nbk], aM);
                        aH = MFMA32(fBT[mb], fU0[nbk], aH); aH = MFMA32(fKT[mb], fVT[nbk], aH);
                        const int col = 32 * nbk + r;
#pragma unroll
                        for (int g4 = 0; g4 < 4; ++g4) {
                            const int kb = 2 * mb + (g4 >> 1), q2 = 2 * (g4 & 1) + hh;
                            f32x4 hv; hv.x = gk[mb][4 * g4] * aH[4 * g4]; hv.y = gk[mb][4 * g4 + 1] * aH[4 * g4 + 1]; hv.z = gk[mb][4 * g4 + 2] * aH[4 * g4 + 2]; hv.w = gk[mb][4 * g4 + 3] * aH[4 * g4 + 3];
                            *(f32x4*)(Hrec + (((col >> 4) * 4 + kb) * 64 + q2 * 16 + (col & 15)) * 4) = hv;
                        }
                        const int sm = col >> 5, jpm = 4 * ((col >> 4) & 1) + (col & 3), qm2 = (col & 15) >> 2;
#pragma unroll
                        for (int reg = 0; reg < 16; ++reg) {
                            const int kp = 32 * mb + KOFF(reg) + 4 * hh;
                            const float mv = gk[mb][reg] * ((kp == col ? 1.0f : 0.0f) + aM[reg]);
                            MI[(((kp >> 4) * 2 + sm) * 64 + qm2 * 16 + (kp & 15)) * 8 + jpm] = (bf16_t)f2bf(mv);
                        }
                    }
                WAVE_LDS_FENCE();
                unsigned char* MGrec = C.ws + OFF_RWMG + rec * RWMG_REC;
#pragma unroll
                for (int it = 0; it < 8; ++it) *(u32x4*)(MGrec + (size_t)(it * 64 + lane) * 16) = *(const LAS u32x4*)(RA + (it * 64 + lane) * 16);
#pragma unroll
                for (int it = 0; it < 2; ++it) *(u32x4*)(MGrec + 8192 + (size_t)(it * 64 + lane) * 16) = *(const LAS u32x4*)((LAS unsigned char*)MAT + (it * 64 + lane) * 16);
                WAVE_LDS_FENCE();
            }
        }
    }
}

__device__ __forceinline__ void phase_attn_prep(Ctx& C, int l, int w0, int nw) {
    bf16_t* PA = WSP(bf16_t, OFF_PA);
    const int e = C.lane;
    const float na_qn = C.ka->in[I_NAQN][l * 64 + e], na_kn = C.ka->in[I_NAKN][l * 64 + e], wa_qn = C.ka->in[I_WAQN][l * 64 + e], wa_kn = C.ka->in[I_WAKN][l * 64 + e];
    const int m16 = e & 15;
    const float inv = powf(10000.0f, -(float)m16 / 16.0f);
    for (long uidx = w0; uidx < (long)MT * 26; uidx += nw) {
        const int r = (int)(uidx / 26), v = (int)(uidx % 26);
        int col; float nwt, scl; bool rope;
        if (v < 8) { col = v * 64; nwt = na_qn; scl = 0.125f; rope = false; }
        else if (v < 16) { col = 512 + (v - 8) * 64; nwt = na_kn; scl = 1.0f; rope = false; }
        else if (v < 24) { col = 1536 + (v - 16) * 64; nwt = wa_qn; scl = 0.125f; rope = true; }
        else { col = 2048 + (v - 24) * 64; nwt = wa_kn; scl = 1.0f; rope = true; }
        bf16_t* p = PA + (size_t)r * PAW + col + e;
        const float x = bf2f(*p);
        const float ss = wave_sum(x * x);
        float y = x * rsqrtf(ss * (1.0f / 64.0f) + EPS) * nwt * scl;
        if (rope && r < SEQ) {
            const int pos = (e >> 5) ? (r & 63) : (r >> 6);
            const float ang = (float)pos * inv;
            float sn, cs; sincosf(ang, &sn, &cs);
            const bool lo = (e & 31) < 16;
            const float yp = __shfl(y, lo ? e + 16 : e - 16);
            y = lo ? (y * cs - yp * sn) : (yp * sn + y * cs);
        }
        if (v < 8 || (v >= 16 && v < 24)) *p = (bf16_t)f2bf(y);
        else {
            bf16_t* kt = v < 16 ? WSP(bf16_t, OFF_KTN) + (size_t)((v - 8) * (MT / 32) + (r >> 5)) * 2048 : WSP(bf16_t, OFF_KTW) + (size_t)((v - 24) * (MT / 32) + (r >> 5)) * 2048;
            kt[(((e >> 4) * 64 + ((e >> 3) & 1) * 32 + (r & 31)) << 3) + (e & 7)] = (bf16_t)f2bf(y);
        }
    }
}

__device__ __forceinline__ float hg_lb(Ctx& C, int l, int d, int c) {
    if (l == 0) return 0.f;
    const float a0 = C.ka->in[I_HGLB][(size_t)(d * DEPTH + 0) * 512 + c], a1 = C.ka->in[I_HGLB][(size_t)(d * DEPTH + 1) * 512 + c];
    const float m = fmaxf(a0, a1); const float e0 = expf(a0 - m), e1 = expf(a1 - m);
    return e1 / (e0 + e1);
}
struct HgThread { float lc[16], kd[16]; float tot[4]; };
__device__ __forceinline__ void hg_gates(Ctx& C, int l, int d, int h, int tc, int k, int J, LAS float* TOT, HgThread& T) {
    const float* P = WSP(float, OFF_P32);
    const float lb = hg_lb(C, l, d, h * 128 + k);
    float gg[16];
#pragma unroll
    for (int i = 0; i < 16; ++i) {
        const float fr = P[(size_t)(64 * tc + 16 * J + i) * P32W + 512 + d * 512 + h * 128 + k];
        const float f = lb + (1.0f - lb) * sigmoidf_(fr);
        gg[i] = __logf(f); T.kd[i] = 1.0f - f;
    }
    if (d == 0) { float a = 0.f;
#pragma unroll
        for (int i = 0; i < 16; ++i) { a += gg[i]; T.lc[i] = a; }
        TOT[J * 128 + k] = a;
    } else { float a = 0.f;
#pragma unroll
        for (int i = 15; i >= 0; --i) { a += gg[i]; T.lc[i] = a; }
        TOT[J * 128 + k] = a;
    }
    __syncthreads();
#pragma unroll
    for (int m = 0; m < 4; ++m) T.tot[m] = TOT[m * 128 + k];
}
__device__ __forceinline__ void hg_it(Ctx& C, int h, int tc, int v, int J, LAS unsigned char* IT) {
    const float* P = WSP(float, OFF_P32);
    float x[16];
#pragma unroll
    for (int i = 0; i < 16; ++i) x[i] = P[(size_t)(64 * tc + 16 * J + i) * P32W + 1536 + h * 128 + v];
    u32x4 w0, w1;
    w0.x = pk2(x[0], x[1]); w0.y = pk2(x[2], x[3]); w0.z = pk2(x[4], x[5]); w0.w = pk2(x[6], x[7]);
    w1.x = pk2(x[8], x[9]); w1.y = pk2(x[10], x[11]); w1.z = pk2(x[12], x[13]); w1.w = pk2(x[14], x[15]);
    *(LAS u32x4*)(IT + v * 144 + J * 32) = w0; *(LAS u32x4*)(IT + v * 144 + J * 32 + 16) = w1;
}
__device__ __forceinline__ void phase_hg_A(Ctx& C, int l, int b0, int nb) {
    float* HGL = WSP(float, OFF_HGL); float* HGD = WSP(float, OFF_HGD);
    LAS unsigned char* KT = C.lds;
    LAS unsigned char* IT = C.lds + 18432;
    LAS float* TOT = (LAS float*)(C.lds + 36864);
    const int k = C.tid & 127, J = C.tid >> 7;
    for (int u = b0; u < 2 * 4 * NCH; u += nb) {
        const int d = u / (4 * NCH), h = (u / NCH) % 4, c = u % NCH;
        const int tc = d == 0 ? (c + NCH - 4) % NCH : NCH - 1 - c;
        __syncthreads();
        HgThread T; hg_gates(C, l, d, h, tc, k, J, TOT, T);
        float rest = 0.f;
#pragma unroll
        for (int m = 0; m < 4; ++m) if (d == 0 ? (m >= J) : (m <= J)) rest += T.tot[m];
        float kh[16];
#pragma unroll
        for (int i = 0; i < 16; ++i) kh[i] = T.kd[i] * __expf(rest - T.lc[i]);
        { u32x4 w0, w1;
          w0.x = pk2(kh[0], kh[1]); w0.y = pk2(kh[2], kh[3]); w0.z = pk2(kh[4], kh[5]); w0.w = pk2(kh[6], kh[7]);
          w1.x = pk2(kh[8], kh[9]); w1.y = pk2(kh[10], kh[11]); w1.z = pk2(kh[12], kh[13]); w1.w = pk2(kh[14], kh[15]);
          *(LAS u32x4*)(KT + k * 144 + J * 32) = w0; *(LAS u32x4*)(KT + k * 144 + J * 32 + 16) = w1; }
        hg_it(C, h, tc, k, J, IT);
        if (J == 0) HGD[(size_t)((d * 4 + h) * NCH + c) * 128 + k] = __expf((T.tot[0] + T.tot[1]) + (T.tot[2] + T.tot[3]));
        __syncthreads();
        const int r = C.lane & 31, hh = C.lane >> 5, vb = C.wave >> 1;
        float* outp = HGL + (size_t)((d * 4 + h) * NCH + c) * 16384;
#pragma unroll
        for (int t2 = 0; t2 < 2; ++t2) {
            const int kb = 2 * (C.wave & 1) + t2;
            f32x16 acc;
#pragma unroll
            for (int i = 0; i < 16; ++i) acc[i] = 0.f;
#pragma unroll
            for (int st = 0; st < 4; ++st) {
                const bf16x8 af = *(const LAS bf16x8*)(IT + (32 * vb + r) * 144 + st * 32 + hh * 16);
                const bf16x8 bf = *(const LAS bf16x8*)(KT + (32 * kb + r) * 144 + st * 32 + hh * 16);
                acc = MFMA32(af, bf, acc);
            }
#pragma unroll
            for (int reg = 0; reg < 16; ++reg) outp[(size_t)(32 * vb + KOFF(reg) + 4 * hh) * 128 + 32 * kb + r] = acc[reg];
        }
    }
}
__device__ __forceinline__ void phase_hg_B(Ctx& C, int b0, int nb) {
    const float* HGL = WSP(float, OFF_HGL); const float* HGD = WSP(float, OFF_HGD); bf16_t* SPT = WSP(bf16_t, OFF_SPT);
    for (int e = b0 * NT + C.tid; e < 8 * 16384; e += nb * NT) {
        const int dh = e >> 14, vk = e & 16383, k = vk & 127;
        float st = 0.f;
        const float* p = HGL + (size_t)dh * NCH * 16384 + vk; const float* dp = HGD + (size_t)dh * NCH * 128 + k; bf16_t* o = SPT + (size_t)dh * NCH * 16384 + vk;
#pragma unroll 4
        for (int c = 0; c < NCH; ++c) { const float Lc = p[(size_t)c * 16384], Dc = dp[c * 128]; o[(size_t)c * 16384] = (bf16_t)f2bf(st); st = Dc * st + Lc; }
    }
}
__device__ __forceinline__ void phase_hg_C(Ctx& C, int l, int b0, int nb, int nch  ) {
    const float* P = WSP(float, OFF_P32); const bf16_t* SPT = WSP(bf16_t, OFF_SPT); bf16_t* YB = WSP(bf16_t, OFF_YB);
    LAS unsigned char* KS = C.lds;
    LAS unsigned char* QJ = C.lds + 17408;
    LAS unsigned char* IT = C.lds + 17408 + 69632;
    LAS float* TOT = (LAS float*)(C.lds + 105472);
    LAS float* RED = (LAS float*)(C.lds + 107520);
    const int k = C.tid & 127, J = C.tid >> 7;
    const int tl = C.lane & 15, qd = C.lane >> 4, I = C.wave >> 1, vh = C.wave & 1;
    for (int u = b0; u < 4 * nch; u += nb) {
        const int h = u / nch, tc = u % nch;
        f32x4 oT[4];
#pragma unroll
        for (int i = 0; i < 4; ++i) oT[i] = (f32x4){0.f, 0.f, 0.f, 0.f};
#pragma unroll 1
        for (int d = 0; d < 2; ++d) {
            const int cd = d == 0 ? (tc + 4) % NCH : NCH - 1 - tc;
            __syncthreads();
            {
                HgThread T; hg_gates(C, l, d, h, tc, k, J, TOT, T);
                float qv[16];
#pragma unroll
                for (int i = 0; i < 16; ++i) qv[i] = P[(size_t)(64 * tc + 16 * J + i) * P32W + h * 128 + k];
#pragma unroll
                for (int i = 0; i < 16; ++i) *(LAS bf16_t*)(KS + (16 * J + i) * 272 + 2 * k) = (bf16_t)f2bf(T.kd[i] * __expf(fminf(-T.lc[i], 80.f)));
#pragma unroll
                for (int Jp = 0; Jp < 4; ++Jp) {
                    if (d == 0 ? (Jp > J) : (Jp < J)) continue;
                    float Pj = 0.f;
#pragma unroll
                    for (int m = 0; m < 4; ++m) if (d == 0 ? (m >= Jp && m < J) : (m > J && m <= Jp)) Pj += T.tot[m];
#pragma unroll
                    for (int i = 0; i < 16; ++i) *(LAS bf16_t*)(QJ + (Jp * 64 + 16 * J + i) * 272 + 2 * k) = (bf16_t)f2bf(qv[i] * __expf(T.lc[i] + Pj));
                }
                hg_it(C, h, tc, k, J, IT);
            }
            __syncthreads();
            u32x2 att[4];
#pragma unroll
            for (int Jb = 0; Jb < 4; ++Jb) {
                att[Jb] = (u32x2){0u, 0u};
                if (d == 0 ? (Jb > I) : (Jb < I)) continue;
                f32x4 acc = {0.f, 0.f, 0.f, 0.f};
#pragma unroll
                for (int ks = 0; ks < 4; ++ks) {
                    const bf16x8 af = *(const LAS bf16x8*)(KS + (16 * Jb + tl) * 272 + ks * 64 + qd * 16);
                    const bf16x8 bf = *(const LAS bf16x8*)(QJ + (Jb * 64 + 16 * I + tl) * 272 + ks * 64 + qd * 16);
                    acc = MFMA16(af, bf, acc);
                }
                if (Jb == I) {
#pragma unroll
                    for (int reg = 0; reg < 4; ++reg) { const int sl = 4 * qd + reg; const bool valid = d == 0 ? (sl <= tl) : (sl >= tl); acc[reg] = valid ? acc[reg] : 0.f; }
                }
                att[Jb].x = pk2(acc[0], acc[1]); att[Jb].y = pk2(acc[2], acc[3]);
            }
#pragma unroll
            for (int pr = 0; pr < 2; ++pr) {
                const int Ja = 2 * pr, Jc = 2 * pr + 1;
                const bool anyv = d == 0 ? (Ja <= I) : (Jc >= I);
                if (!anyv) continue;
                u32x4 bw; bw.x = att[Ja].x; bw.y = att[Ja].y; bw.z = att[Jc].x; bw.w = att[Jc].y;
                const bf16x8 bf = __builtin_bit_cast(bf16x8, bw);
#pragma unroll
                for (int vb = 0; vb < 4; ++vb) {
                    const int v = 16 * (4 * vh + vb) + tl;
                    const u32x2 a0 = *(const LAS u32x2*)(IT + v * 144 + Ja * 32 + qd * 8), a1 = *(const LAS u32x2*)(IT + v * 144 + Jc * 32 + qd * 8);
                    u32x4 aw; aw.x = a0.x; aw.y = a0.y; aw.z = a1.x; aw.w = a1.y;
                    oT[vb] = MFMA16(__builtin_bit_cast(bf16x8, aw), bf, oT[vb]);
                }
            }
            const bf16_t* sp = SPT + (size_t)((d * 4 + h) * NCH + cd) * 16384;
            const int Je = d == 0 ? 0 : 3;
#pragma unroll
            for (int ks = 0; ks < 4; ++ks) {
                const bf16x8 bf = *(const LAS bf16x8*)(QJ + (Je * 64 + 16 * I + tl) * 272 + ks * 64 + qd * 16);
#pragma unroll
                for (int vb = 0; vb < 4; ++vb) {
                    const bf16x8 af = *(const bf16x8*)(sp + (size_t)(16 * (4 * vh + vb) + tl) * 128 + ks * 32 + qd * 8);
                    oT[vb] = MFMA16(af, bf, oT[vb]);
                }
            }
        }
        float ss = 0.f;
#pragma unroll
        for (int vb = 0; vb < 4; ++vb) ss += (oT[vb][0] * oT[vb][0] + oT[vb][1] * oT[vb][1]) + (oT[vb][2] * oT[vb][2] + oT[vb][3] * oT[vb][3]);
        ss += __shfl_xor(ss, 16); ss += __shfl_xor(ss, 32);
        __syncthreads();
        if (qd == 0) RED[C.wave * 16 + tl] = ss;
        __syncthreads();
        const float rstd = rsqrtf((RED[(2 * I) * 16 + tl] + RED[(2 * I + 1) * 16 + tl]) * (1.0f / 128.0f) + EPS);
        const int row = 64 * tc + 16 * I + tl;
#pragma unroll
        for (int vb = 0; vb < 4; ++vb) {
            const int v0 = 16 * (4 * vh + vb) + 4 * qd;
            const f32x4 nw = *(const f32x4*)(C.ka->in[I_HGNORM] + l * 512 + h * 128 + v0);
            const f32x4 gv = *(const f32x4*)(P + (size_t)row * P32W + 2048 + h * 128 + v0);
            u32x2 w; w.x = pg8::cvt_pk_bf16(oT[vb][0] * rstd * nw.x * siluf_(gv.x), oT[vb][1] * rstd * nw.y * siluf_(gv.y));
            w.y = pg8::cvt_pk_bf16(oT[vb][2] * rstd * nw.z * siluf_(gv.z), oT[vb][3] * rstd * nw.w * siluf_(gv.w));
            *(u32x2*)(YB + (size_t)row * 512 + h * 128 + v0) = w;
        }
    }
}

constexpr int RW_NJOBS = 64, RW_RING = 9, RW_SLOT = 14336;
__device__ __forceinline__ void phase_rw_scan(Ctx& C, int b0, int nb) {
    float* RO2 = WSP(float, OFF_RO2);
    LAS unsigned char* slot = C.lds;
    const int lane = C.lane, wv = C.wave;
    for (int jb = b0; jb < RW_NJOBS; jb += nb) {
        const int x = jb & 7, y = jb >> 3, dh = x * 2 + (y >> 2), vs = y & 3, d = dh >> 3, h = dh & 7;
        const unsigned char* mg = C.ws + OFF_RWMG + (size_t)dh * RW_NCK * RWMG_REC;
        const unsigned char* hr = C.ws + OFF_RWH + (size_t)dh * RW_NCK * RWH_REC + (size_t)vs * 4096;
        __syncthreads();
#define RW_DMA(cc) do { LAS unsigned char* dst_ = slot + ((cc) % RW_RING) * RW_SLOT; \
            _Pragma("unroll") for (int i = 0; i < 10; ++i) __builtin_amdgcn_global_load_lds((const unsigned*)(mg + (size_t)(cc) * RWMG_REC + (size_t)(i * 64 + lane) * 16), (LAS unsigned*)(dst_ + i * 1024), 16, 0, 0); \
            _Pragma("unroll") for (int i = 0; i < 4; ++i) __builtin_amdgcn_global_load_lds((const unsigned*)(hr + (size_t)(cc) * RWH_REC + (size_t)(i * 64 + lane) * 16), (LAS unsigned*)(dst_ + (10 + i) * 1024), 16, 0, 0); } while (0)
        if (wv == 1 || wv == 2) { const int par = wv - 1;
#pragma unroll
            for (int k4 = 0; k4 < 4; ++k4) RW_DMA(2 * k4 + par); }
        f32x4 acc[4];
#pragma unroll
        for (int i = 0; i < 4; ++i) acc[i] = (f32x4){0.f, 0.f, 0.f, 0.f};
        const int vl = lane & 15, q = lane >> 4;
#pragma unroll 1
        for (int cc = -1; cc < RW_NCK; ++cc) {
            if (wv == 1 || wv == 2) {
                const int par = wv - 1, nx = cc + 1;
                if ((nx & 1) == par) {
                    asm volatile("s_waitcnt vmcnt(42)" ::: "memory");
                } else if (cc >= 0) {
                    const int nn = cc + 8 < RW_NCK ? cc + 8 : RW_NCK - 1;
                    if (cc + 8 < RW_NCK) { RW_DMA(nn); } else { LAS unsigned char* dst_ = slot + ((cc + 8) % RW_RING) * RW_SLOT;
#pragma unroll
                        for (int i = 0; i < 14; ++i) __builtin_amdgcn_global_load_lds((const unsigned*)(mg + (size_t)nn * RWMG_REC + (size_t)lane * 16), (LAS unsigned*)(dst_ + i * 1024), 16, 0, 0); }
                }
            } else if (wv == 0 && cc >= 0) {
                const LAS unsigned char* sl = slot + (cc % RW_RING) * RW_SLOT;
                bf16x8 bfr[2];
                asm volatile("s_nop 7\n\ts_nop 7" ::: "memory");
#pragma unroll
                for (int s2 = 0; s2 < 2; ++s2) { u32x4 w; w.x = pg8::cvt_pk_bf16(acc[2 * s2][0], acc[2 * s2][1]); w.y = pg8::cvt_pk_bf16(acc[2 * s2][2], acc[2 * s2][3]); w.z = pg8::cvt_pk_bf16(acc[2 * s2 + 1][0], acc[2 * s2 + 1][1]); w.w = pg8::cvt_pk_bf16(acc[2 * s2 + 1][2], acc[2 * s2 + 1][3]);
                    bfr[s2] = __builtin_bit_cast(bf16x8, w); }
                const int rc = d == 0 ? (cc + RW_NCK - 16) % RW_NCK : RW_NCK - 1 - cc;
                float* rop = RO2 + ((size_t)d * MT + 16 * rc) * 512 + h * 64 + 16 * vs + vl;
                f32x4 oacc = {0.f, 0.f, 0.f, 0.f};
#pragma unroll
                for (int s2 = 0; s2 < 2; ++s2) oacc = MFMA16(*(const LAS bf16x8*)(sl + 8192 + (s2 * 64 + lane) * 16), bfr[s2], oacc);
#pragma unroll
                for (int reg = 0; reg < 4; ++reg) { const int i = 4 * q + reg; rop[(size_t)(d ? 15 - i : i) * 512] = oacc[reg]; }
#pragma unroll
                for (int kb = 0; kb < 4; ++kb) {
                    f32x4 a = *(const LAS f32x4*)(sl + 10240 + (kb * 64 + lane) * 16);
#pragma unroll
                    for (int s2 = 0; s2 < 2; ++s2) a = MFMA16(*(const LAS bf16x8*)(sl + ((kb * 2 + s2) * 64 + lane) * 16), bfr[s2], a);
                    acc[kb] = a;
                }
            }
            asm volatile("s_waitcnt lgkmcnt(0)" ::: "memory"); __builtin_amdgcn_s_barrier(); asm volatile("" ::: "memory");
        }
        asm volatile("s_waitcnt vmcnt(0)" ::: "memory");
#undef RW_DMA
    }
}
__device__ __forceinline__ void phase_rw_finish(Ctx& C, int l, int w0, int nw, int rows) {
    const float* VV = WSP(float, OFF_VV); const float* GS = WSP(float, OFF_GS); const float* RO = WSP(float, OFF_RO); const float* BON = WSP(float, OFF_BON); const float* RO2 = WSP(float, OFF_RO2);
    bf16_t* YB = WSP(bf16_t, OFF_YB) + (size_t)1 * MT * 512;
    const int e = C.lane;
    for (int uidx = w0; uidx < rows * 8; uidx += nw) {
        const int r = uidx >> 3, h = uidx & 7, c = h * 64 + e;
        const float o = (RO[(size_t)r * 512 + c] + RO[((size_t)MT + r) * 512 + c]) + (RO2[(size_t)r * 512 + c] + RO2[((size_t)MT + r) * 512 + c]);
        const float mu = wave_sum_fast(o) * (1.0f / 64.0f);
        const float dv = o - mu;
        const float var = wave_sum_fast(dv * dv) * (1.0f / 64.0f);
        const float on = dv * rsqrtf(var + RW_GN_EPS) * C.ka->in[I_RWLNW][l * 512 + c] + C.ka->in[I_RWLNB][l * 512 + c];
        const float y = (on + (BON[(size_t)r * 8 + h] + BON[((size_t)MT + r) * 8 + h]) * VV[(size_t)r * 512 + c]) * GS[(size_t)r * 512 + c];
        YB[(size_t)r * 512 + c] = (bf16_t)f2bf(y);
    }
}

typedef float f32x4u __attribute__((ext_vector_type(4), aligned(4)));
__device__ __forceinline__ float swap32_sum(float x) { auto t = __builtin_amdgcn_permlane32_swap(__float_as_uint(x), __float_as_uint(x), false, false); return __uint_as_float(t[0]) + __uint_as_float(t[1]); }
__device__ __forceinline__ f32x16 qk_tile(const bf16_t* Kp  , const bf16x8 (&qf)[4], int r, int h) {
    f32x16 acc;
#pragma unroll
    for (int i = 0; i < 16; ++i) acc[i] = 0.f;
    const bf16_t* p = Kp + (size_t)r * PAW + 8 * h;
#pragma unroll
    for (int s = 0; s < 4; ++s) { const bf16x8 kf = *(const bf16x8*)(p + 16 * s); acc = MFMA32(kf, qf[s], acc); }
    return acc;
}
__device__ __forceinline__ void pv_tile(f32x16 (&o)[2], const bf16_t* VTp  , const f32x16& p, int r, int h) {
#pragma unroll
    for (int s = 0; s < 2; ++s) {
        u32x4 pw; pw.x = pg8::cvt_pk_bf16(p[8 * s + 0], p[8 * s + 1]); pw.y = pg8::cvt_pk_bf16(p[8 * s + 2], p[8 * s + 3]); pw.z = pg8::cvt_pk_bf16(p[8 * s + 4], p[8 * s + 5]); pw.w = pg8::cvt_pk_bf16(p[8 * s + 6], p[8 * s + 7]);
        const bf16x8 pb = __builtin_bit_cast(bf16x8, pw);
#pragma unroll
        for (int blk = 0; blk < 2; ++blk) {
            const bf16_t* vp = VTp + (size_t)(32 * blk + r) * MT + 16 * s + 4 * h;
            const u32x2 lo = *(const u32x2*)vp, hi = *(const u32x2*)(vp + 8);
            u32x4 vw; vw.x = lo.x; vw.y = lo.y; vw.z = hi.x; vw.w = hi.y;
            o[blk] = MFMA32(__builtin_bit_cast(bf16x8, vw), pb, o[blk]);
        }
    }
}
__device__ __forceinline__ void phase_attn(Ctx& C, int l, int w0, int nw) {
    const bf16_t* PA = WSP(bf16_t, OFF_PA); bf16_t* YB = WSP(bf16_t, OFF_YB);
    const bf16_t* VTN = WSP(bf16_t, OFF_VTN); const bf16_t* VTW = WSP(bf16_t, OFF_VTW);
    const float* PB = WSP(float, OFF_PB); const float* MREF = WSP(float, OFF_MREF);
    const int r = C.lane & 31, h = C.lane >> 5;
    constexpr int NJT = 2048 + 64;
    for (int job = w0; job < 2 * NJT; job += nw) {
        const int type = __builtin_amdgcn_readfirstlane(job / NJT), jj = __builtin_amdgcn_readfirstlane(job % NJT), qt = jj >> 3, hd = jj & 7;
        const int q0 = qt * 32;
        const bool lat = qt < 256;
        if (!lat && l == DEPTH - 1) continue;
        const float Mr = MREF[type];
        bf16x8 qf[4];
        { const bf16_t* qp = PA + (size_t)(q0 + r) * PAW + (type == 0 ? 0 : 1536) + hd * 64 + 8 * h;
#pragma unroll
          for (int s = 0; s < 4; ++s) qf[s] = *(const bf16x8*)(qp + 16 * s); }
        f32x16 o[2];
#pragma unroll
        for (int i = 0; i < 16; ++i) { o[0][i] = 0.f; o[1][i] = 0.f; }
        float lsum = 0.f;
        const int kcol = type == 0 ? 512 + hd * 64 : 2048 + (hd >> 2) * 64;
        const bf16_t* VT = type == 0 ? VTN + (size_t)(hd * (MT / 32)) * 2048 : VTW + (size_t)((hd >> 2) * (MT / 32)) * 2048;
        const bf16_t* KT = type == 0 ? WSP(bf16_t, OFF_KTN) + (size_t)(hd * (MT / 32)) * 2048 : WSP(bf16_t, OFF_KTW) + (size_t)((hd >> 2) * (MT / 32)) * 2048;
        const int i_g = qt >> 1, j_g = (qt & 1) * 32 + r;
        int rs = i_g - 4; rs = rs < 0 ? 0 : (rs > 120 ? 120 : rs);
        int cs = j_g - 8; cs = cs < 0 ? 0 : (cs > 48 ? 48 : cs);
        const int dl0 = -4 > -qt ? -4 : -qt, dl1 = 4 < 255 - qt ? 4 : 255 - qt;
        const int n_loc = !lat ? 0 : (type == 0 ? 16 : dl1 - dl0 + 1), nt = n_loc + CTX / 32;
#define ATT_KEY0(t) ((t) >= n_loc ? SEQ + 32 * ((t) - n_loc) : (type == 0 ? (rs + ((t) >> 1)) * 64 + 32 * ((t) & 1) : (qt + dl0 + (t)) * 32))
#define ATT_LOADK(kf, key0) do { const bf16_t* kp_ = KT + (size_t)((key0) >> 5) * 2048 + C.lane * 8; _Pragma("unroll") for (int s = 0; s < 4; ++s) kf[s] = *(const bf16x8*)(kp_ + s * 512); } while (0)
#define ATT_LOADV(vf, key0) do { const bf16_t* vp_ = VT + (size_t)((key0) >> 5) * 2048 + C.lane * 8; _Pragma("unroll") for (int s = 0; s < 2; ++s) _Pragma("unroll") for (int blk = 0; blk < 2; ++blk) vf[s][blk] = *(const u32x4*)(vp_ + (s * 2 + blk) * 512); } while (0)
        bf16x8 kc[4], kn[4]; u32x4 vc[2][2], vn[2][2];
        { const int k0 = ATT_KEY0(0); ATT_LOADK(kc, k0); ATT_LOADV(vc, k0); }
#pragma unroll 1
        for (int t = 0; t < nt; ++t) {
            { const int tn = t + 1 < nt ? t + 1 : t; const int k1 = ATT_KEY0(tn); ATT_LOADK(kn, k1); ATT_LOADV(vn, k1); }
            f32x16 acc;
#pragma unroll
            for (int i = 0; i < 16; ++i) acc[i] = 0.f;
#pragma unroll
            for (int s = 0; s < 4; ++s) acc = MFMA32(kc[s], qf[s], acc);
            f32x16 p;
            if (t >= n_loc) {
#pragma unroll
                for (int reg = 0; reg < 16; ++reg) { p[reg] = __expf(acc[reg] - Mr); lsum += p[reg]; }
            } else if (type == 0) {
                const int a = t >> 1, cc = t & 1;
                const float* brow = PB + (size_t)(hd * 15 + (rs + a - i_g + 7)) * 128 + (32 * cc + 4 * h - j_g + 63);
                const int lo = cs - 32 * cc - 4 * h;
#pragma unroll
                for (int g = 0; g < 4; ++g) {
                    const f32x4u b4 = *(const f32x4u*)(brow + 8 * g);
#pragma unroll
                    for (int q = 0; q < 4; ++q) { const int reg = 4 * g + q; const bool valid = (unsigned)(KOFF(reg) - lo) < 16u;
                        const float e = __expf(acc[reg] + b4[q] - Mr); p[reg] = valid ? e : 0.f; lsum += p[reg]; }
                }
            } else {
                const int dl = dl0 + t;
#pragma unroll
                for (int reg = 0; reg < 16; ++reg) { const int kr = KOFF(reg) + 4 * h; const bool valid = dl == -4 ? (kr >= r) : (dl == 4 ? (kr <= r) : true);
                    const float e = __expf(acc[reg] - Mr); p[reg] = valid ? e : 0.f; lsum += p[reg]; }
            }
#pragma unroll
            for (int s = 0; s < 2; ++s) {
                u32x4 pw; pw.x = pg8::cvt_pk_bf16(p[8 * s + 0], p[8 * s + 1]); pw.y = pg8::cvt_pk_bf16(p[8 * s + 2], p[8 * s + 3]); pw.z = pg8::cvt_pk_bf16(p[8 * s + 4], p[8 * s + 5]); pw.w = pg8::cvt_pk_bf16(p[8 * s + 6], p[8 * s + 7]);
                const bf16x8 pb = __builtin_bit_cast(bf16x8, pw);
#pragma unroll
                for (int blk = 0; blk < 2; ++blk) o[blk] = MFMA32(__builtin_bit_cast(bf16x8, vc[s][blk]), pb, o[blk]);
            }
#pragma unroll
            for (int s = 0; s < 4; ++s) kc[s] = kn[s];
#pragma unroll
            for (int s = 0; s < 2; ++s)
#pragma unroll
                for (int blk = 0; blk < 2; ++blk) vc[s][blk] = vn[s][blk];
        }
#undef ATT_KEY0
#undef ATT_LOADK
#undef ATT_LOADV
        float ltot = swap32_sum(lsum);
        if (type == 1) ltot += __expf(C.ka->in[I_WASINK][l * 8 + hd] - Mr);
        const float inv = 1.0f / ltot;
        bf16_t* yp = YB + (size_t)(2 + type) * MT * 512 + (size_t)(q0 + r) * 512 + hd * 64 + 4 * h;
#pragma unroll
        for (int blk = 0; blk < 2; ++blk)
#pragma unroll
            for (int g = 0; g < 4; ++g) {
                u32x2 w; w.x = pg8::cvt_pk_bf16(o[blk][4 * g] * inv, o[blk][4 * g + 1] * inv); w.y = pg8::cvt_pk_bf16(o[blk][4 * g + 2] * inv, o[blk][4 * g + 3] * inv);
                *(u32x2*)(yp + 32 * blk + 8 * g) = w;
            }
    }
}
__device__ __forceinline__ void phase_attn_tables(Ctx& C, int l, int w0, int nw) {
    const bf16_t* PA = WSP(bf16_t, OFF_PA); bf16_t* VTN = WSP(bf16_t, OFF_VTN); bf16_t* VTW = WSP(bf16_t, OFF_VTW);
    LAS unsigned char* tile = C.lds + C.wave * 9216;
    const int lane = C.lane;
    for (int u = w0; u < 10 * NCH; u += nw) {
        const int hd = u / NCH, tt = u % NCH, t0 = tt * 64;
        const int vcol = hd < 8 ? 1024 + hd * 64 : 2176 + (hd - 8) * 64;
#pragma unroll
        for (int it = 0; it < 8; ++it) { const int row = 8 * it + (lane >> 3), ch = lane & 7;
            *(LAS u32x4*)(tile + row * 144 + ch * 16) = *(const u32x4*)(PA + (size_t)(t0 + row) * PAW + vcol + ch * 8); }
        LDS_WAIT(); asm volatile("" ::: "memory");
        bf16_t* dst = (hd < 8 ? VTN + (size_t)(hd * (MT / 32) + 2 * tt) * 2048 : VTW + (size_t)((hd - 8) * (MT / 32) + 2 * tt) * 2048);
        { const int rr = lane & 31, hh = lane >> 5;
#pragma unroll
          for (int kt2 = 0; kt2 < 2; ++kt2)
#pragma unroll
            for (int s2 = 0; s2 < 2; ++s2)
#pragma unroll
                for (int blk = 0; blk < 2; ++blk) {
                    unsigned e[8];
#pragma unroll
                    for (int j = 0; j < 8; ++j) e[j] = *(const LAS bf16_t*)(tile + (32 * kt2 + 16 * s2 + 8 * (j >> 2) + 4 * hh + (j & 3)) * 144 + 2 * (32 * blk + rr));
                    u32x4 w; w.x = e[0] | (e[1] << 16); w.y = e[2] | (e[3] << 16); w.z = e[4] | (e[5] << 16); w.w = e[6] | (e[7] << 16);
                    *(u32x4*)(dst + (size_t)kt2 * 2048 + ((s2 * 2 + blk) * 64 + lane) * 8) = w;
                }
        }
        LDS_WAIT(); asm volatile("" ::: "memory");
    }
    float* PB = WSP(float, OFF_PB);
    const float* rpb = C.ka->in[I_NARPB] + (size_t)l * 8 * 15 * 31;
    for (int idx = w0 * 64 + lane; idx < 8 * 15 * 128; idx += nw * 64) { const int x = idx & 127, hr = idx >> 7; PB[idx] = (x >= 48 && x < 79) ? rpb[hr * 31 + x - 48] : 0.f; }
    if (w0 == 0) {
        float mb = 0.f;
        for (int i = lane; i < 8 * 15 * 31; i += 64) mb = fmaxf(mb, fabsf(rpb[i]));
        mb = wave_max(mb);
        const float nq = wave_max(fabsf(C.ka->in[I_NAQN][l * 64 + lane])), nk = wave_max(fabsf(C.ka->in[I_NAKN][l * 64 + lane]));
        const float wq = wave_max(fabsf(C.ka->in[I_WAQN][l * 64 + lane])), wk = wave_max(fabsf(C.ka->in[I_WAKN][l * 64 + lane]));
        const float sk = wave_max(lane < 8 ? C.ka->in[I_WASINK][l * 8 + lane] : -1e30f);
        if (lane == 0) { float* M = WSP(float, OFF_MREF); M[0] = 8.08f * nq * nk + mb; M[1] = fmaxf(8.08f * wq * wk, sk); }
    }
}

__device__ __forceinline__ void phase_combine(Ctx& C, int rows) {
    const bf16_t* PROJ = WSP(bf16_t, OFF_P32); bf16_t* MG = WSP(bf16_t, OFF_H);
    const size_t n8 = (size_t)rows * D / 8;
    for (size_t i = (size_t)C.bid * NT + C.tid; i < n8; i += (size_t)C.G * NT) {
        const size_t r = i / (D / 8), c8 = i % (D / 8);
        float a[8];
#pragma unroll
        for (int j = 0; j < 8; ++j) a[j] = 0.f;
#pragma unroll
        for (int g = 0; g < 4; ++g) {
            const u32x4 w = *(const u32x4*)(PROJ + r * GLW + g * D + c8 * 8);
            a[0] += bf2f(w.x & 0xffffu); a[1] += bf2f(w.x >> 16); a[2] += bf2f(w.y & 0xffffu); a[3] += bf2f(w.y >> 16);
            a[4] += bf2f(w.z & 0xffffu); a[5] += bf2f(w.z >> 16); a[6] += bf2f(w.w & 0xffffu); a[7] += bf2f(w.w >> 16);
        }
        u32x4 o; o.x = pk2(a[0], a[1]); o.y = pk2(a[2], a[3]); o.z = pk2(a[4], a[5]); o.w = pk2(a[6], a[7]);
        *(u32x4*)(MG + r * D + c8 * 8) = o;
    }
}

constexpr int PH_PRO = 2, PH_PER_LAYER = 14, N_PHASES = PH_PRO + DEPTH * PH_PER_LAYER;

__global__ void __launch_bounds__(NT, 2) mk_fwd(Args args) {
    extern __shared__ __attribute__((aligned(16))) unsigned char lds_raw[];
    Ctx C;
    C.lds = (LAS unsigned char*)lds_raw;
    C.tid = threadIdx.x; C.lane = C.tid & 63; C.wave = __builtin_amdgcn_readfirstlane(C.tid >> 6);
    C.bid = blockIdx.x; C.G = gridDim.x;
    C.ka = (const Args __attribute__((address_space(4)))*)__builtin_amdgcn_kernarg_segment_ptr(); C.out = args.out; C.ws = args.ws;
    volatile LAS unsigned* MISC = (volatile LAS unsigned*)(C.lds + MISC_OFF);
    for (int u = C.tid; u < (LDS_BYTES - RING_BYTES) / 4; u += NT) ((LAS unsigned*)(C.lds + RING_BYTES))[u] = 0u;
    __syncthreads();
    const int lo = args.ph_lo, hi = args.ph_hi;
    XcdBarrier bar; bar.bar = WSP(unsigned, OFF_CTL) + 4096; bar.x = 0; bar.st = nullptr;
    const bool multi = (hi - lo) > 1;
    if (multi) bar = xcd_barrier_post(WSP(unsigned, OFF_CTL) + 4096, MISC + 8);
#ifndef PH_MASK
#define PH_MASK 0xFFFF
#endif
#ifndef PRO_MASK
#define PRO_MASK 3
#endif
#define IN(k) (lo <= (k) && (k) < hi)
#define LEN(j) (((PH_MASK) >> (j)) & 1)
#define SEAM(k) do { if (IN(k) && IN((k) + 1)) xcd_barrier(bar); } while (0)

    if ((PRO_MASK & 1) && IN(0)) { relaunder(C); phase_convert(C, 0, 127, C.bid, C.G); phase_ada_partial(C); } SEAM(0);
    if ((PRO_MASK & 2) && IN(1)) { relaunder(C); phase_ada_reduce(C); } SEAM(1);

#pragma unroll
    for (int l = 0; l < DEPTH; ++l) {
        const int pb = PH_PRO + l * PH_PER_LAYER;
        if (LEN(0) && IN(pb + 0)) { relaunder(C); if (l > 0) phase_convert(C, l, 127 - 21, C.bid, C.G); phase_norm(C, l, C.ka->in[I_NF1] + (size_t)l * D, 0, l > 0 ? 22 : 0, MT, l == 0 ? 1 : 0); } SEAM(pb + 0);
        if (LEN(1) && IN(pb + 1)) { relaunder(C);
            pg8::Gemm g{WSP(bf16_t, OFF_H), WSP(bf16_t, OFF_WI1), 1 << 20, 0};
            pg8::StaticOrder S; S.init(MT, 2 * DFF, C.G, C.bid);
            pg8::EpiSwiGLU E{WSP(bf16_t, OFF_G)};
            pg8::gemm_phase<pg8::EpiSwiGLU, true, true, pg8::StaticOrder, D, D, D, 0>(C.lds, g, S, E, C.tid);
            if (PROBE_MODE == 3) { pg8::gemm_phase<pg8::EpiSwiGLU, true, true, pg8::StaticOrder, D, D, D, 0>(C.lds, g, S, E, C.tid); }
        } SEAM(pb + 1);
        if (LEN(2) && IN(pb + 2)) { relaunder(C);
            { pg8::Gemm g{WSP(bf16_t, OFF_G), WSP(bf16_t, OFF_WO1), 1 << 20, 0};
              pg8::StaticOrder S; S.init(SEQ, D, C.G, C.bid);
              pg8::EpiResid<true> E{WSP(float, OFF_X), mod_ptr(C, l, 0, 2), mod_ptr(C, l, 1, 2), nullptr, l == 0 ? C.ka->in[I_X] : WSP(float, OFF_X)};
              pg8::gemm_phase<pg8::EpiResid<true>, true, true, pg8::StaticOrder, DFF, DFF, DFF, 0>(C.lds, g, S, E, C.tid); }
            { relaunder(C); pg8::Gemm g{WSP(bf16_t, OFF_G), WSP(bf16_t, OFF_WO1), 1 << 20, 0};
              pg8::SplitOrder S{SEQ / 256, D / 256, 22, C.G, C.bid};
              pg8::EpiPart<true> E{WSP(float, OFF_P32), mod_ptr(C, l, 1, 2)};
              pg8::gemm_phase<pg8::EpiPart<true>, true, true, pg8::SplitOrder, 256, DFF, DFF, 256>(C.lds, g, S, E, C.tid); }
        } SEAM(pb + 2);
        if (LEN(3) && IN(pb + 3)) { relaunder(C); phase_norm(C, l, C.ka->in[I_NMIX] + (size_t)l * D, 3, 22, MT, l == 0 ? 2 : 0); } SEAM(pb + 3);
        if (LEN(4) && IN(pb + 4)) { relaunder(C);
            pg8::Gemm g{WSP(bf16_t, OFF_H), WSP(bf16_t, OFF_WIN), 1 << 20, 0};
            pg8::StaticOrder S; S.init(MT, PTOT, C.G, C.bid);
            pg8::EpiWin E{WSP(float, OFF_P32), WSP(bf16_t, OFF_PA), WSP(bf16_t, OFF_GL), 0};
            pg8::gemm_phase<pg8::EpiWin, true, true, pg8::StaticOrder, D, D, D, 0>(C.lds, g, S, E, C.tid);
            if (PROBE_MODE == 3) { pg8::gemm_phase<pg8::EpiWin, true, true, pg8::StaticOrder, D, D, D, 0>(C.lds, g, S, E, C.tid); }
        } SEAM(pb + 4);
        if (LEN(5) && IN(pb + 5)) { relaunder(C);
            phase_rw_prep(C, l, C.bid, C.G);
            __syncthreads();
            phase_attn_prep(C, l, C.bid * NWAVES + C.wave, C.G * NWAVES);
            phase_attn_tables(C, l, C.bid * NWAVES + C.wave, C.G * NWAVES);
            if (PROBE_MODE == 1) phase_attn_tables(C, l, C.bid * NWAVES + C.wave, C.G * NWAVES);
            __syncthreads();
            phase_hg_A(C, l, C.bid, C.G);
            if (PROBE_MODE == 1) phase_hg_A(C, l, C.bid, C.G);
        } SEAM(pb + 5);
        if (LEN(6) && IN(pb + 6)) { relaunder(C);
            if (C.G >= 256) {
                if (C.bid < RW_NJOBS) phase_rw_scan(C, C.bid, RW_NJOBS);
                else { const int b = C.bid - RW_NJOBS, n = C.G - RW_NJOBS; phase_hg_B(C, b, n); phase_attn(C, l, b * NWAVES + C.wave, n * NWAVES);
                    if (l + 1 < DEPTH) { __syncthreads(); phase_convert(C, l + 1, 21, b, n); }
                    if (PROBE_MODE == 11) { phase_hg_B(C, b, n); phase_attn(C, l, b * NWAVES + C.wave, n * NWAVES); }
                    if (PROBE_MODE == 12) { phase_attn(C, l, b * NWAVES + C.wave, n * NWAVES); } if (PROBE_MODE == 13) { phase_hg_B(C, b, n); } }
            } else {
                phase_rw_scan(C, C.bid, C.G); phase_hg_B(C, C.bid, C.G); phase_attn(C, l, C.bid * NWAVES + C.wave, C.G * NWAVES);
                if (l + 1 < DEPTH) { __syncthreads(); phase_convert(C, l + 1, 21, C.bid, C.G); }
            }
        } SEAM(pb + 6);
        if (LEN(7) && IN(pb + 7)) { relaunder(C); phase_hg_C(C, l, C.bid, C.G, l == DEPTH - 1 ? SEQ / 64 : NCH); phase_rw_finish(C, l, C.bid * NWAVES + C.wave, C.G * NWAVES, l == DEPTH - 1 ? SEQ : MT);
        } SEAM(pb + 7);
        if (LEN(8) && IN(pb + 8)) { relaunder(C);
            pg8::Gemm g{WSP(bf16_t, OFF_YB), WSP(bf16_t, OFF_WBR), 8, (size_t)MT * 512};
            pg8::StaticOrder S; S.init(l == DEPTH - 1 ? SEQ : MT, 4 * D, C.G, C.bid);
            pg8::EpiMerge E{WSP(bf16_t, OFF_GL), WSP(bf16_t, OFF_P32)};
            pg8::gemm_phase<pg8::EpiMerge, true, true, pg8::StaticOrder, 512, 512, 512, 0>(C.lds, g, S, E, C.tid);
            if (PROBE_MODE == 3) { pg8::gemm_phase<pg8::EpiMerge, true, true, pg8::StaticOrder, 512, 512, 512, 0>(C.lds, g, S, E, C.tid); }
        } SEAM(pb + 8);
        if (LEN(9) && IN(pb + 9)) { relaunder(C); phase_combine(C, l == DEPTH - 1 ? SEQ : MT); } SEAM(pb + 9);
        if (LEN(10) && IN(pb + 10)) { relaunder(C);
            { pg8::Gemm g{WSP(bf16_t, OFF_H), WSP(bf16_t, OFF_WOUT), 1 << 20, 0};
              pg8::StaticOrder S; S.init(SEQ, D, C.G, C.bid);
              pg8::EpiResid<false> E{WSP(float, OFF_X), mod_ptr(C, l, 0, 5), mod_ptr(C, l, 1, 5), nullptr, WSP(float, OFF_X)};
              pg8::gemm_phase<pg8::EpiResid<false>, true, true, pg8::StaticOrder, D, D, D, 0>(C.lds, g, S, E, C.tid); }
            if (l < DEPTH - 1) { relaunder(C);
              pg8::Gemm g{WSP(bf16_t, OFF_H), WSP(bf16_t, OFF_WOUT), 1 << 20, 0};
              pg8::SplitOrder S{SEQ / 256, D / 256, 8, C.G, C.bid};
              pg8::EpiPart<false> E{WSP(float, OFF_P32), mod_ptr(C, l, 1, 5)};
              pg8::gemm_phase<pg8::EpiPart<false>, true, true, pg8::SplitOrder, 256, D, D, 256>(C.lds, g, S, E, C.tid); }
        } SEAM(pb + 10);
        if (LEN(11) && IN(pb + 11)) { relaunder(C); phase_norm(C, l, C.ka->in[I_NF2] + (size_t)l * D, 6, l < DEPTH - 1 ? 8 : 0, l == DEPTH - 1 ? SEQ : MT, 0); } SEAM(pb + 11);
        if (LEN(12) && IN(pb + 12)) { relaunder(C);
            pg8::Gemm g{WSP(bf16_t, OFF_H), WSP(bf16_t, OFF_WI2), 1 << 20, 0};
            pg8::StaticOrder S; S.init(l == DEPTH - 1 ? SEQ : MT, 2 * DFF, C.G, C.bid);
            pg8::EpiSwiGLU E{WSP(bf16_t, OFF_G)};
            pg8::gemm_phase<pg8::EpiSwiGLU, true, true, pg8::StaticOrder, D, D, D, 0>(C.lds, g, S, E, C.tid);
            if (PROBE_MODE == 3) { pg8::gemm_phase<pg8::EpiSwiGLU, true, true, pg8::StaticOrder, D, D, D, 0>(C.lds, g, S, E, C.tid); }
        } SEAM(pb + 12);
        if (LEN(13) && IN(pb + 13)) { relaunder(C);
            { pg8::Gemm g{WSP(bf16_t, OFF_G), WSP(bf16_t, OFF_WO2), 1 << 20, 0};
              pg8::StaticOrder S; S.init(SEQ, D, C.G, C.bid);
              pg8::EpiResid<true> E{WSP(float, OFF_X), mod_ptr(C, l, 0, 8), mod_ptr(C, l, 1, 8), l == DEPTH - 1 ? C.out : nullptr, WSP(float, OFF_X)};
              pg8::gemm_phase<pg8::EpiResid<true>, true, true, pg8::StaticOrder, DFF, DFF, DFF, 0>(C.lds, g, S, E, C.tid); }
            if (l < DEPTH - 1) { relaunder(C);
              pg8::Gemm g{WSP(bf16_t, OFF_G), WSP(bf16_t, OFF_WO2), 1 << 20, 0};
              pg8::SplitOrder S{SEQ / 256, D / 256, 22, C.G, C.bid};
              pg8::EpiPart<true> E{WSP(float, OFF_P32), mod_ptr(C, l, 1, 8)};
              pg8::gemm_phase<pg8::EpiPart<true>, true, true, pg8::SplitOrder, 256, DFF, DFF, 256>(C.lds, g, S, E, C.tid); }
        } SEAM(pb + 13);
    }
#undef IN
#undef SEAM
}

extern "C" void kernel_launch(void* const* d_in, const int* in_sizes, int n_in, void* d_out, int out_size, void* d_ws, size_t ws_size, hipStream_t stream) {
    static int grid = 0;
    if (grid == 0) {
        if (n_in != N_IN || out_size != SEQ * D || ws_size < WS_END) { fprintf(stderr, "kernel_launch: unexpected shapes (n_in %d out %d ws %zu)\n", n_in, out_size, ws_size); grid = -1; return; }
        int dev = 0, cus = 0;
        if (hipGetDevice(&dev) != hipSuccess || hipDeviceGetAttribute(&cus, hipDeviceAttributeMultiprocessorCount, dev) != hipSuccess) { grid = -1; return; }
        if (hipFuncSetAttribute((const void*)mk_fwd, hipFuncAttributeMaxDynamicSharedMemorySize, LDS_BYTES) != hipSuccess) { fprintf(stderr, "kernel_launch: hipFuncSetAttribute failed\n"); grid = -1; return; }
        (void)hipGetLastError();
        grid = cus;
    }
    if (grid < 0) return;
    (void)hipMemsetAsync((char*)d_ws + OFF_CTL, 0, CTL_BYTES, stream);
    Args a{};
    for (int i = 0; i < N_IN; ++i) a.in[i] = (const float*)d_in[i];
    a.out = (float*)d_out; a.ws = (unsigned char*)d_ws;
#if MK_ONE_LAUNCH
    a.ph_lo = 0; a.ph_hi = N_PHASES;
    hipLaunchKernelGGL(mk_fwd, dim3(grid), dim3(NT), LDS_BYTES, stream, a);
#else
    for (int ph = 0; ph < N_PHASES; ++ph) {
        a.ph_lo = ph; a.ph_hi = ph + 1;
        hipLaunchKernelGGL(mk_fwd, dim3(grid), dim3(NT), LDS_BYTES, stream, a);
    }
#endif
}
```

Before: 5.803 ms.

## Fuse branch-merge GEMM with gate combine via K-concatenated weights and mid-K rescaling

The four per-branch projections and their sigmoid-gated sum become one GEMM with K = 4*512 over concatenated branch weights. Gate ratios are applied to the accumulator between K-groups (mid-K hook), and the final gate is applied in the epilogue, writing the merged result directly. This removes the separate combine phase and a grid barrier for latent rows, at the cost of extra exp work and gate loads inside the K loop. The same change also vectorises the weight-transpose loads, rewrites attention prep to handle four elements per lane with packed stores, reorders the RWKV chunk schedule, and revises the RWKV finish stage.

```diff
diff --git a/kernel.hip b/kernel.hip
--- a/kernel.hip
+++ b/kernel.hip
@@ -156,7 +156,8 @@
 __host__ __device__ __forceinline__ void stage_rc(int b, int& R, int& C) { const int st = b / 1024, sb = b % 1024, swz = sb ^ (((sb >> 9) & 1) << 5); R = (st >> 1) * 16 + swz / 64; C = (st & 1) * 32 + (swz % 64) / 2; }
 __host__ __device__ __forceinline__ int perm32(int rho) { const int n = rho >> 4, i = rho & 15; return 8 * (i >> 2) + 4 * n + (i & 3); }
 struct Unit { int pm, pn, ks; };
-struct Gemm { const bf16_t* A; const bf16_t* Bt; int a_div; size_t a_gstride; };
+struct Gemm { const bf16_t* A; const bf16_t* Bt; size_t a_gstride; size_t a_kgs; int a_div, b_mod, b_gcol, pad; };
+__device__ __forceinline__ Gemm mkgemm(const bf16_t* A, const bf16_t* Bt) { Gemm g; g.A = A; g.Bt = Bt; g.a_gstride = 0; g.a_kgs = 0; g.a_div = 1 << 20; g.b_mod = 1 << 20; g.b_gcol = 0; g.pad = 0; return g; }
 struct StaticOrder {
     int nM, nN, nwg, G, c;
     __host__ __device__ void init(int M, int N, int G_, int c_) { nM = M / BM; nN = N / BM; nwg = nM * nN; G = G_; c = c_; }
@@ -173,10 +174,11 @@
 };
 __device__ __forceinline__ unsigned cvt_pk_bf16(float lo, float hi) { unsigned r; asm volatile("v_cvt_pk_bf16_f32 %0, %1, %2" : "=v"(r) : "v"(lo), "v"(hi)); return r; }
 
-template <class Epi, bool ALIGN_EPI, bool SP2, class Sched, int KE, int LDA, int LDB, int KSS>
+template <class Epi, bool ALIGN_EPI, bool SP2, class Sched, int KE, int LDA, int LDB, int KSS, int AGRP = 0>
 __device__ __forceinline__ void gemm_phase(LAS unsigned char* lds, const Gemm g, const Sched& S, const Epi& E, const int tid) {
     const int wid = __builtin_amdgcn_readfirstlane(tid >> 6), lane = tid & 63, wr = wid >> 2, wc = wid & 3, fr = lane & 15, fq = lane >> 4;
     constexpr int nt = KE / BK;
+    static_assert(!Epi::MIDK || SP2, "the mid-K hook sits in the SP2 loop only");
     unsigned voffA[2], voffB[2];
 #pragma unroll
     for (int i = 0; i < 2; ++i) { int R, C; stage_rc(tid * 16 + i * 8192, R, C); const int Rb = Epi::PERM ? ((R & ~31) + perm32(R & 31)) : R;
@@ -198,7 +200,8 @@
 #define PG8_BAR __builtin_amdgcn_s_barrier()
 #define PG8_SCHED __builtin_amdgcn_sched_barrier(0)
 #define PG8_ABASE(u) ((const char*)g.A + ((size_t)((u).pn / g.a_div) * g.a_gstride) * 2 + (size_t)(u).pm * 2 * hstepA + (size_t)(u).ks * KSS * 2)
-#define PG8_BBASE(u) ((const char*)g.Bt + (size_t)(u).pn * 2 * hstepB + (size_t)(u).ks * KSS * 2)
+#define PG8_BBASE(u) ((const char*)g.Bt + (size_t)((u).pn % g.b_mod) * 2 * hstepB + ((size_t)((u).pn / g.b_mod) * g.b_gcol + (size_t)(u).ks * KSS) * 2)
+#define PG8_AT(tt) (AGRP ? (size_t)((tt) / (AGRP ? AGRP : 1)) * g.a_kgs + (size_t)((tt) % (AGRP ? AGRP : 1)) * kstep : (size_t)(tt) * kstep)
     Unit cur, nxt; int ui = 0;
     if (!S.next(0, cur)) return;
     f32x4 acc[2][2][4][2];
@@ -231,12 +234,14 @@
 #pragma unroll 1
         for (int t = 0; t < nt; t += 2) {
             const bool last = (t == nt - 2);
-            const char* a1 = cA + (size_t)(t + 1) * kstep;
-            const char* a2 = last ? nA : cA + (size_t)(t + 2) * kstep; const char* b2 = last ? nB : cB + (size_t)(t + 2) * kstep;
-            const char* a3 = a2 + kstep; const char* b3 = b2 + kstep;
+            const char* a1 = cA + PG8_AT(t + 1);
+            const char* a2 = last ? nA : cA + PG8_AT(t + 2); const char* b2 = last ? nB : cB + (size_t)(t + 2) * kstep;
+            const char* a3 = last ? nA + kstep : cA + PG8_AT(t + 3); const char* b3 = b2 + kstep;
             if constexpr (SP2) {
             PG8_LDB(B0, 0, 0); PG8_LDB(B1, 0, 1); PG8_SCHED; PG8_LDA(At, 0, 0); PG8_STAGE(PG8_SA(1, 1), a1 + hstepA, voffA);
-            PG8_WAIT_V(8); PG8_WAIT_L(0); PG8_BAR; PG8_MMA(0, 0, At, B0); PG8_MMA(0, 1, At, B1); PG8_BAR; PG8_SCHED;
+            PG8_WAIT_V(8); PG8_WAIT_L(0); PG8_BAR;
+            if constexpr (Epi::MIDK) { if (t > 0 && (t % (AGRP ? AGRP : 1)) == 0) { int fr3 = fr, fq3 = fq; asm volatile("" : "+v"(fr3), "+v"(fq3)); E.mid(acc, cur, t / (AGRP ? AGRP : 1), wr, wc, fr3, fq3); } }
+            PG8_MMA(0, 0, At, B0); PG8_MMA(0, 1, At, B1); PG8_BAR; PG8_SCHED;
             PG8_LDA(At, 0, 1); PG8_STAGE(PG8_SB(0, 0), b2, voffB); PG8_STAGE(PG8_SB(0, 1), b2 + hstepB, voffB); PG8_STAGE(PG8_SA(0, 0), a2, voffA);
             PG8_WAIT_V(8); PG8_WAIT_L(0); PG8_BAR; PG8_MMA(1, 0, At, B0); PG8_MMA(1, 1, At, B1); PG8_BAR; PG8_SCHED;
             PG8_LDB(B0, 1, 0); PG8_LDB(B1, 1, 1); PG8_SCHED; PG8_LDA(At, 1, 0); PG8_STAGE(PG8_SA(0, 1), a2 + hstepA, voffA);
@@ -292,10 +297,11 @@
 #undef PG8_SCHED
 #undef PG8_ABASE
 #undef PG8_BBASE
+#undef PG8_AT
 }
 
 struct EpiSwiGLU {
-    static constexpr bool PERM = true;
+    static constexpr bool PERM = true, MIDK = false;
     bf16_t* O;
     __device__ __forceinline__ void operator()(const f32x4 (&acc)[2][2][4][2], const Unit& u, int wr, int wc, int fr, int fq) const {
         const int row0 = u.pm * BM + wr * 64 + fr, col0 = u.pn * HALF + wc * 32 + 8 * fq;
@@ -315,7 +321,7 @@
     }
 };
 template <bool HALFGATE> struct EpiResid {
-    static constexpr bool PERM = false;
+    static constexpr bool PERM = false, MIDK = false;
     float* X; const float* gate_lat; const float* gate_ctx; float* out; const float* base;
     __device__ __forceinline__ void operator()(const f32x4 (&acc)[2][2][4][2], const Unit& u, int wr, int wc, int fr, int fq) const {
         const int row0 = u.pm * BM + wr * 64 + fr, col0 = u.pn * BM + wc * 32 + 4 * fq;
@@ -339,7 +345,7 @@
     }
 };
 template <bool HALFGATE> struct EpiPart {
-    static constexpr bool PERM = false;
+    static constexpr bool PERM = false, MIDK = false;
     float* PART; const float* gate_ctx;
     __device__ __forceinline__ void operator()(const f32x4 (&acc)[2][2][4][2], const Unit& u, int wr, int wc, int fr, int fq) const {
         const int row0 = wr * 64 + fr, col0 = u.pn * BM + wc * 32 + 4 * fq;
@@ -361,7 +367,7 @@
     }
 };
 struct EpiWin {
-    static constexpr bool PERM = true;
+    static constexpr bool PERM = true, MIDK = false;
     float* P32; bf16_t* PA; bf16_t* GL; long pn_off;
     __device__ __forceinline__ void operator()(const f32x4 (&acc)[2][2][4][2], const Unit& u0, int wr, int wc, int fr, int fq) const {
         Unit u; u.pm = u0.pm; u.pn = u0.pn + (int)pn_off;
@@ -388,7 +394,7 @@
     }
 };
 struct EpiMerge {
-    static constexpr bool PERM = true;
+    static constexpr bool PERM = true, MIDK = false;
     const bf16_t* GL; bf16_t* PROJ;
     __device__ __forceinline__ void operator()(const f32x4 (&acc)[2][2][4][2], const Unit& u, int wr, int wc, int fr, int fq) const {
         const int row0 = u.pm * BM + wr * 64 + fr, col0 = u.pn * BM + wc * 32 + 8 * fq;
@@ -407,6 +413,48 @@
                     o[6] = v1[2] / (1.0f + __expf(-bf2f(gw.w & 0xffffu))); o[7] = v1[3] / (1.0f + __expf(-bf2f(gw.w >> 16)));
                     u32x4 w; w.x = cvt_pk_bf16(o[0], o[1]); w.y = cvt_pk_bf16(o[2], o[3]); w.z = cvt_pk_bf16(o[4], o[5]); w.w = cvt_pk_bf16(o[6], o[7]);
                     *(u32x4*)(PROJ + ro + bj * HALF) = w; } }
+    }
+};
+struct EpiMergeF {
+    static constexpr bool PERM = true, MIDK = true;
+    const bf16_t* GL; bf16_t* MG;
+    __device__ __forceinline__ void mid(f32x4 (&acc)[2][2][4][2], const Unit& u, int g, int wr, int wc, int fr, int fq) const {
+        const int row0 = u.pm * BM + wr * 64 + fr, col0 = u.pn * BM + wc * 32 + 8 * fq;
+#pragma unroll
+        for (int ai = 0; ai < 2; ++ai)
+#pragma unroll
+            for (int m = 0; m < 4; ++m) { const bf16_t* gp = GL + (size_t)(row0 + ai * HALF + m * 16) * GLW + (size_t)(g - 1) * D + col0;
+#pragma unroll
+                for (int bj = 0; bj < 2; ++bj) {
+                    const u32x4 ga = *(const u32x4*)(gp + bj * HALF), gb = *(const u32x4*)(gp + D + bj * HALF);
+                    const unsigned wa[4] = {ga.x, ga.y, ga.z, ga.w}, wb[4] = {gb.x, gb.y, gb.z, gb.w};
+#pragma unroll
+                    for (int j = 0; j < 4; ++j) {
+                        const float r0 = (1.0f + __expf(-bf2f(wb[j] & 0xffffu))) * __builtin_amdgcn_rcpf(1.0f + __expf(-bf2f(wa[j] & 0xffffu)));
+                        const float r1 = (1.0f + __expf(-bf2f(wb[j] >> 16))) * __builtin_amdgcn_rcpf(1.0f + __expf(-bf2f(wa[j] >> 16)));
+                        acc[ai][bj][m][j >> 1][(j & 1) * 2] *= r0; acc[ai][bj][m][j >> 1][(j & 1) * 2 + 1] *= r1;
+                    }
+                }
+            }
+    }
+    __device__ __forceinline__ void operator()(const f32x4 (&acc)[2][2][4][2], const Unit& u, int wr, int wc, int fr, int fq) const {
+        const int row0 = u.pm * BM + wr * 64 + fr, col0 = u.pn * BM + wc * 32 + 8 * fq;
+#pragma unroll
+        for (int ai = 0; ai < 2; ++ai)
+#pragma unroll
+            for (int m = 0; m < 4; ++m) { const int row = row0 + ai * HALF + m * 16;
+#pragma unroll
+                for (int bj = 0; bj < 2; ++bj) {
+                    const u32x4 gw = *(const u32x4*)(GL + (size_t)row * GLW + 3 * D + col0 + bj * HALF);
+                    const unsigned wg[4] = {gw.x, gw.y, gw.z, gw.w};
+                    float o[8];
+#pragma unroll
+                    for (int j = 0; j < 4; ++j) {
+                        o[2 * j] = acc[ai][bj][m][j >> 1][(j & 1) * 2] * __builtin_amdgcn_rcpf(1.0f + __expf(-bf2f(wg[j] & 0xffffu)));
+                        o[2 * j + 1] = acc[ai][bj][m][j >> 1][(j & 1) * 2 + 1] * __builtin_amdgcn_rcpf(1.0f + __expf(-bf2f(wg[j] >> 16)));
+                    }
+                    u32x4 w; w.x = cvt_pk_bf16(o[0], o[1]); w.y = cvt_pk_bf16(o[2], o[3]); w.z = cvt_pk_bf16(o[4], o[5]); w.w = cvt_pk_bf16(o[6], o[7]);
+                    *(u32x4*)(MG + (size_t)row * D + col0 + bj * HALF) = w; } }
     }
 };
 }
@@ -426,18 +474,25 @@
     C.tid = t; C.lane = t & 63; C.wave = __builtin_amdgcn_readfirstlane(t >> 6); C.bid = __builtin_amdgcn_readfirstlane(b); C.G = __builtin_amdgcn_readfirstlane(g);
 }
 
-__device__ __forceinline__ void transpose_item(const float* W, int K, int N, bf16_t* WT, int mode, LAS float* scr, int item, int lane) {
+__device__ __forceinline__ void transpose_item(const float* W, int K, int N, bf16_t* WT, int mode, LAS float* scr, int item, int lane, int ldw = 0, int coff = 0) {
+    if (ldw == 0) ldw = K;
     const int nblk = N / 32, kb = item / nblk, nb = item % nblk, k0 = 64 * kb, n0 = 32 * nb;
     int drow0 = n0;
     if (mode == 1) { const int half = n0 / DFF, j0 = n0 % DFF; drow0 = 256 * (j0 / 128) + 128 * half + (j0 % 128); }
-#pragma unroll 8
-    for (int i = 0; i < 32; ++i) { const int kk = 2 * i + (lane >> 5); scr[kk * 33 + (lane & 31)] = W[(size_t)(k0 + kk) * N + n0 + (lane & 31)]; }
+    { const int kr = lane >> 3, n4 = lane & 7;
+      f32x4 v[8];
+#pragma unroll
+      for (int i = 0; i < 8; ++i) v[i] = *(const f32x4*)(W + (size_t)(k0 + 8 * i + kr) * N + n0 + 4 * n4);
+#pragma unroll
+      for (int i = 0; i < 8; ++i)
+#pragma unroll
+          for (int j = 0; j < 4; ++j) scr[(8 * i + kr) * 33 + 4 * n4 + j] = v[i][j]; }
     LDS_WAIT(); asm volatile("" ::: "memory");
     const int c = lane & 7;
 #pragma unroll
     for (int j = 0; j < 4; ++j) { const int n = (lane >> 3) + 8 * j; const LAS float* s = scr + (8 * c) * 33 + n;
         u32x4 o; o.x = pk2(s[0 * 33], s[1 * 33]); o.y = pk2(s[2 * 33], s[3 * 33]); o.z = pk2(s[4 * 33], s[5 * 33]); o.w = pk2(s[6 * 33], s[7 * 33]);
-        *(u32x4*)(WT + (size_t)(drow0 + n) * K + k0 + 8 * c) = o; }
+        *(u32x4*)(WT + (size_t)(drow0 + n) * ldw + coff + k0 + 8 * c) = o; }
     LDS_WAIT(); asm volatile("" ::: "memory");
 }
 __device__ __forceinline__ void phase_convert(Ctx& C, int l, int mask, int b0, int nbk) {
@@ -452,7 +507,7 @@
         if (r < I_WO) { if (mask & 4) transpose_item(C.ka->in[I_F1WO] + (size_t)l * DFF * D, DFF, D, WSP(bf16_t, OFF_WO1), 0, scr, r, C.lane); continue; } r -= I_WO;
         if (r < I_WO) { if (mask & 8) transpose_item(C.ka->in[I_F2WO] + (size_t)l * DFF * D, DFF, D, WSP(bf16_t, OFF_WO2), 0, scr, r, C.lane); continue; } r -= I_WO;
         if (r < I_IN) { if (mask & 16) transpose_item(C.ka->in[I_WIN] + (size_t)l * D * PTOT, D, PTOT, WSP(bf16_t, OFF_WIN), 0, scr, r, C.lane); continue; } r -= I_IN;
-        if (r < 4 * I_BR) { const int g = r / I_BR; if (mask & 32) transpose_item(C.ka->in[I_WBR] + ((size_t)l * 4 + g) * 512 * D, 512, D, WSP(bf16_t, OFF_WBR) + (size_t)g * D * 512, 0, scr, r % I_BR, C.lane); continue; } r -= 4 * I_BR;
+        if (r < 4 * I_BR) { const int g = r / I_BR; if (mask & 32) transpose_item(C.ka->in[I_WBR] + ((size_t)l * 4 + g) * 512 * D, 512, D, WSP(bf16_t, OFF_WBR), 0, scr, r % I_BR, C.lane, 4 * 512, g * 512); continue; } r -= 4 * I_BR;
         if (mask & 64) transpose_item(C.ka->in[I_WOUT] + (size_t)l * D * D, D, D, WSP(bf16_t, OFF_WOUT), 0, scr, r, C.lane);
     }
     if (!(mask & 64)) return;
@@ -548,7 +603,7 @@
     const int c = C.tid, h = c >> 6, e = c & 63, lane = C.lane;
     const float kkw = C.ka->in[I_RWKK][l * 512 + c], kaw = C.ka->in[I_RWKA][l * 512 + c], rkw = C.ka->in[I_RWRK][l * 512 + c];
     for (int unit = b0; unit < 2 * RW_NCK; unit += nb) {
-        const int grp = unit >> 1, d = unit & 1;
+        const int d = unit & 1, sq_ = RW_NCK - 1 - (unit >> 1), grp = d == 0 ? (sq_ + RW_NCK - 16) % RW_NCK : RW_NCK - 1 - sq_;
         const int r0 = grp * TB;
         const bool hp0 = (r0 != 0 && r0 != SEQ), hnl = (r0 + TB != SEQ && r0 + TB != MT);
         __syncthreads();
@@ -809,37 +864,52 @@
     }
 }
 
+struct PrepW { float nw[4][4]; float inv[4]; };
+__device__ __forceinline__ void attn_prep_unit(Ctx& C, const PrepW& W, bf16_t* PA, int u, int lane) {
+    const int li = lane & 15, g = lane >> 4;
+    const int rp = u / 13, v = u - rp * 13;
+    int r, col, kind;
+    if (v < 12) { const int k6 = v % 6; r = 2 * rp + v / 6; kind = k6 >> 1; col = (kind == 0 ? 0 : kind == 1 ? 512 : 1536) + 256 * (k6 & 1) + 64 * g; }
+    else { r = 2 * rp + (g >> 1); kind = 3; col = 2048 + 64 * (g & 1); }
+    bf16_t* p = PA + (size_t)r * PAW + col + 4 * li;
+    const uint2 raw = *(const uint2*)p;
+    float x[4] = {bf2f(raw.x & 0xffffu), bf2f(raw.x >> 16), bf2f(raw.y & 0xffffu), bf2f(raw.y >> 16)};
+    const float ss = row16_sum(x[0] * x[0] + x[1] * x[1] + x[2] * x[2] + x[3] * x[3]);
+    const float rs = rsqrtf(ss * (1.0f / 64.0f) + EPS) * ((kind & 1) ? 1.0f : 0.125f);
+    float y[4];
+#pragma unroll
+    for (int j = 0; j < 4; ++j) y[j] = x[j] * rs * (kind == 0 ? W.nw[0][j] : kind == 1 ? W.nw[1][j] : kind == 2 ? W.nw[2][j] : W.nw[3][j]);
+    if (kind >= 2 && r < SEQ) {
+        const int pos = (li >> 3) ? (r & 63) : (r >> 6);
+        const bool lo = (li & 7) < 4;
+        const int src = lane + (lo ? 4 : -4);
+#pragma unroll
+        for (int j = 0; j < 4; ++j) {
+            const float ang = (float)pos * W.inv[j];
+            const float sn = __sinf(ang), cs = __cosf(ang);
+            const float yp = __shfl(y[j], src);
+            y[j] = lo ? (y[j] * cs - yp * sn) : (yp * sn + y[j] * cs);
+        }
+    }
+    uint2 o; o.x = pk2(y[0], y[1]); o.y = pk2(y[2], y[3]);
+    if (!(kind & 1)) *(uint2*)p = o;
+    else {
+        const int hd = (col - (kind == 1 ? 512 : 2048)) >> 6;
+        bf16_t* kt = (kind == 1 ? WSP(bf16_t, OFF_KTN) : WSP(bf16_t, OFF_KTW)) + (size_t)(hd * (MT / 32) + (r >> 5)) * 2048;
+        *(uint2*)(kt + ((((li >> 2) * 64 + ((li >> 1) & 1) * 32 + (r & 31)) << 3) + 4 * (li & 1))) = o;
+    }
+}
 __device__ __forceinline__ void phase_attn_prep(Ctx& C, int l, int w0, int nw) {
     bf16_t* PA = WSP(bf16_t, OFF_PA);
-    const int e = C.lane;
-    const float na_qn = C.ka->in[I_NAQN][l * 64 + e], na_kn = C.ka->in[I_NAKN][l * 64 + e], wa_qn = C.ka->in[I_WAQN][l * 64 + e], wa_kn = C.ka->in[I_WAKN][l * 64 + e];
-    const int m16 = e & 15;
-    const float inv = powf(10000.0f, -(float)m16 / 16.0f);
-    for (long uidx = w0; uidx < (long)MT * 26; uidx += nw) {
-        const int r = (int)(uidx / 26), v = (int)(uidx % 26);
-        int col; float nwt, scl; bool rope;
-        if (v < 8) { col = v * 64; nwt = na_qn; scl = 0.125f; rope = false; }
-        else if (v < 16) { col = 512 + (v - 8) * 64; nwt = na_kn; scl = 1.0f; rope = false; }
-        else if (v < 24) { col = 1536 + (v - 16) * 64; nwt = wa_qn; scl = 0.125f; rope = true; }
-        else { col = 2048 + (v - 24) * 64; nwt = wa_kn; scl = 1.0f; rope = true; }
-        bf16_t* p = PA + (size_t)r * PAW + col + e;
-        const float x = bf2f(*p);
-        const float ss = wave_sum(x * x);
-        float y = x * rsqrtf(ss * (1.0f / 64.0f) + EPS) * nwt * scl;
-        if (rope && r < SEQ) {
-            const int pos = (e >> 5) ? (r & 63) : (r >> 6);
-            const float ang = (float)pos * inv;
-            float sn, cs; sincosf(ang, &sn, &cs);
-            const bool lo = (e & 31) < 16;
-            const float yp = __shfl(y, lo ? e + 16 : e - 16);
-            y = lo ? (y * cs - yp * sn) : (yp * sn + y * cs);
-        }
-        if (v < 8 || (v >= 16 && v < 24)) *p = (bf16_t)f2bf(y);
-        else {
-            bf16_t* kt = v < 16 ? WSP(bf16_t, OFF_KTN) + (size_t)((v - 8) * (MT / 32) + (r >> 5)) * 2048 : WSP(bf16_t, OFF_KTW) + (size_t)((v - 24) * (MT / 32) + (r >> 5)) * 2048;
-            kt[(((e >> 4) * 64 + ((e >> 3) & 1) * 32 + (r & 31)) << 3) + (e & 7)] = (bf16_t)f2bf(y);
-        }
-    }
+    const int lane = C.lane, li = lane & 15;
+    PrepW W;
+#pragma unroll
+    for (int j = 0; j < 4; ++j) {
+        W.nw[0][j] = C.ka->in[I_NAQN][l * 64 + 4 * li + j]; W.nw[1][j] = C.ka->in[I_NAKN][l * 64 + 4 * li + j];
+        W.nw[2][j] = C.ka->in[I_WAQN][l * 64 + 4 * li + j]; W.nw[3][j] = C.ka->in[I_WAKN][l * 64 + 4 * li + j];
+        W.inv[j] = powf(10000.0f, -(float)(4 * (li & 3) + j) / 16.0f);
+    }
+    for (int u = w0; u < (MT / 2) * 13; u += nw) attn_prep_unit(C, W, PA, u, lane);
 }
 
 __device__ __forceinline__ float hg_lb(Ctx& C, int l, int d, int c) {
@@ -888,10 +958,19 @@
     LAS unsigned char* IT = C.lds + 18432;
     LAS float* TOT = (LAS float*)(C.lds + 36864);
     const int k = C.tid & 127, J = C.tid >> 7;
-    for (int u = b0; u < 2 * 4 * NCH; u += nb) {
+    unsigned* ctr = WSP(unsigned, OFF_CTL) + 71680 + l;
+    LAS int* su = (LAS int*)(C.lds + 40960);
+    int nxt = 0;
+    if (C.tid == 0) nxt = (int)atomicAdd(ctr, 1u);
+    for (;;) {
+        __syncthreads();
+        if (C.tid == 0) *su = nxt;
+        __syncthreads();
+        const int u = *su;
+        if (u >= 2 * 4 * NCH) break;
+        if (C.tid == 0) nxt = (int)atomicAdd(ctr, 1u);
         const int d = u / (4 * NCH), h = (u / NCH) % 4, c = u % NCH;
         const int tc = d == 0 ? (c + NCH - 4) % NCH : NCH - 1 - c;
-        __syncthreads();
         HgThread T; hg_gates(C, l, d, h, tc, k, J, TOT, T);
         float rest = 0.f;
 #pragma unroll
@@ -927,12 +1006,19 @@
 }
 __device__ __forceinline__ void phase_hg_B(Ctx& C, int b0, int nb) {
     const float* HGL = WSP(float, OFF_HGL); const float* HGD = WSP(float, OFF_HGD); bf16_t* SPT = WSP(bf16_t, OFF_SPT);
-    for (int e = b0 * NT + C.tid; e < 8 * 16384; e += nb * NT) {
-        const int dh = e >> 14, vk = e & 16383, k = vk & 127;
-        float st = 0.f;
+    for (int e = b0 * NT + C.tid; e < 8 * 8192; e += nb * NT) {
+        const int dh = e >> 13, vk = (e & 8191) * 2, k = vk & 127;
+        float s0 = 0.f, s1 = 0.f;
         const float* p = HGL + (size_t)dh * NCH * 16384 + vk; const float* dp = HGD + (size_t)dh * NCH * 128 + k; bf16_t* o = SPT + (size_t)dh * NCH * 16384 + vk;
-#pragma unroll 4
-        for (int c = 0; c < NCH; ++c) { const float Lc = p[(size_t)c * 16384], Dc = dp[c * 128]; o[(size_t)c * 16384] = (bf16_t)f2bf(st); st = Dc * st + Lc; }
+        static_assert(NCH % 12 == 0, "twelve chunks per batch");
+#pragma unroll 1
+        for (int c0 = 0; c0 < NCH; c0 += 12) {
+            float2 Lc[12], Dc[12];
+#pragma unroll
+            for (int i = 0; i < 12; ++i) { Lc[i] = *(const float2*)(p + (size_t)(c0 + i) * 16384); Dc[i] = *(const float2*)(dp + (c0 + i) * 128); }
+#pragma unroll
+            for (int i = 0; i < 12; ++i) { *(unsigned*)(o + (size_t)(c0 + i) * 16384) = pk2(s0, s1); s0 = Dc[i].x * s0 + Lc[i].x; s1 = Dc[i].y * s1 + Lc[i].y; }
+        }
     }
 }
 __device__ __forceinline__ void phase_hg_C(Ctx& C, int l, int b0, int nb, int nch  ) {
@@ -1048,30 +1134,44 @@
         const unsigned char* mg = C.ws + OFF_RWMG + (size_t)dh * RW_NCK * RWMG_REC;
         const unsigned char* hr = C.ws + OFF_RWH + (size_t)dh * RW_NCK * RWH_REC + (size_t)vs * 4096;
         __syncthreads();
-#define RW_DMA(cc) do { LAS unsigned char* dst_ = slot + ((cc) % RW_RING) * RW_SLOT; \
-            _Pragma("unroll") for (int i = 0; i < 10; ++i) __builtin_amdgcn_global_load_lds((const unsigned*)(mg + (size_t)(cc) * RWMG_REC + (size_t)(i * 64 + lane) * 16), (LAS unsigned*)(dst_ + i * 1024), 16, 0, 0); \
-            _Pragma("unroll") for (int i = 0; i < 4; ++i) __builtin_amdgcn_global_load_lds((const unsigned*)(hr + (size_t)(cc) * RWH_REC + (size_t)(i * 64 + lane) * 16), (LAS unsigned*)(dst_ + (10 + i) * 1024), 16, 0, 0); } while (0)
-        if (wv == 1 || wv == 2) { const int par = wv - 1;
-#pragma unroll
-            for (int k4 = 0; k4 < 4; ++k4) RW_DMA(2 * k4 + par); }
+#define RW_PIECE(cc, i) __builtin_amdgcn_global_load_lds((const unsigned*)(((i) < 10 ? mg + (size_t)(cc) * RWMG_REC + (size_t)((i) * 64 + lane) * 16 : hr + (size_t)(cc) * RWH_REC + (size_t)(((i) - 10) * 64 + lane) * 16)), \
+            (LAS unsigned*)(slot + ((cc) % RW_RING) * RW_SLOT + (i) * 1024), 16, 0, 0)
+        if (wv >= 1) {
+#pragma unroll 1
+            for (int k8 = 0; k8 < 8; ++k8) { RW_PIECE(k8, wv - 1); RW_PIECE(k8, wv + 6); } }
         f32x4 acc[4];
 #pragma unroll
         for (int i = 0; i < 4; ++i) acc[i] = (f32x4){0.f, 0.f, 0.f, 0.f};
         const int vl = lane & 15, q = lane >> 4;
+        struct Ops { bf16x8 g[2], m[4][2]; f32x4 h[4]; };
+#define RW_LDS_LOAD(R, ck) do { const LAS unsigned char* sl_ = slot + ((ck) % RW_RING) * RW_SLOT; \
+            _Pragma("unroll") for (int s2 = 0; s2 < 2; ++s2) R.g[s2] = *(const LAS bf16x8*)(sl_ + 8192 + (s2 * 64 + lane) * 16); \
+            _Pragma("unroll") for (int kb = 0; kb < 4; ++kb) { R.h[kb] = *(const LAS f32x4*)(sl_ + 10240 + (kb * 64 + lane) * 16); \
+                _Pragma("unroll") for (int s2 = 0; s2 < 2; ++s2) R.m[kb][s2] = *(const LAS bf16x8*)(sl_ + ((kb * 2 + s2) * 64 + lane) * 16); } } while (0)
+#define RW_LOADER_STEP(ck) do { if ((ck) >= 0) { const int nn = (ck) + 8 < RW_NCK ? (ck) + 8 : RW_NCK - 1; \
+                __builtin_amdgcn_global_load_lds((const unsigned*)(mg + (size_t)nn * RWMG_REC + (size_t)((wv - 1) * 64 + lane) * 16), (LAS unsigned*)(slot + (((ck) + 8) % RW_RING) * RW_SLOT + (wv - 1) * 1024), 16, 0, 0); \
+                __builtin_amdgcn_global_load_lds((const unsigned*)((wv + 6) < 10 ? mg + (size_t)nn * RWMG_REC + (size_t)((wv + 6) * 64 + lane) * 16 : hr + (size_t)nn * RWH_REC + (size_t)((wv + 6 - 10) * 64 + lane) * 16), (LAS unsigned*)(slot + (((ck) + 8) % RW_RING) * RW_SLOT + (wv + 6) * 1024), 16, 0, 0); } \
+            asm volatile("s_waitcnt vmcnt(12)" ::: "memory"); } while (0)
+#define RW_BAR() do { asm volatile("s_waitcnt lgkmcnt(0)" ::: "memory"); __builtin_amdgcn_s_barrier(); asm volatile("" ::: "memory"); } while (0)
+        if (wv >= 1) {
+            RW_LOADER_STEP(-2);
+            asm volatile("" ::: "memory"); __builtin_amdgcn_s_barrier(); asm volatile("" ::: "memory");
+            RW_LOADER_STEP(-1);
+            RW_BAR();
 #pragma unroll 1
-        for (int cc = -1; cc < RW_NCK; ++cc) {
-            if (wv == 1 || wv == 2) {
-                const int par = wv - 1, nx = cc + 1;
-                if ((nx & 1) == par) {
-                    asm volatile("s_waitcnt vmcnt(42)" ::: "memory");
-                } else if (cc >= 0) {
-                    const int nn = cc + 8 < RW_NCK ? cc + 8 : RW_NCK - 1;
-                    if (cc + 8 < RW_NCK) { RW_DMA(nn); } else { LAS unsigned char* dst_ = slot + ((cc + 8) % RW_RING) * RW_SLOT;
-#pragma unroll
-                        for (int i = 0; i < 14; ++i) __builtin_amdgcn_global_load_lds((const unsigned*)(mg + (size_t)nn * RWMG_REC + (size_t)lane * 16), (LAS unsigned*)(dst_ + i * 1024), 16, 0, 0); }
-                }
-            } else if (wv == 0 && cc >= 0) {
-                const LAS unsigned char* sl = slot + (cc % RW_RING) * RW_SLOT;
+            for (int cc = 0; cc < RW_NCK; ++cc) {
+                int lane = C.lane; asm volatile("" : "+v"(lane));
+                RW_LOADER_STEP(cc);
+                RW_BAR();
+            }
+        } else {
+            asm volatile("" ::: "memory"); __builtin_amdgcn_s_barrier(); asm volatile("" ::: "memory");
+            Ops R;
+            RW_LDS_LOAD(R, 0);
+            RW_BAR();
+#pragma unroll 1
+            for (int cc = 0; cc < RW_NCK; ++cc) {
+                int lane = C.lane; asm volatile("" : "+v"(lane)); const int vl = lane & 15, q = lane >> 4;
                 bf16x8 bfr[2];
                 asm volatile("s_nop 7\n\ts_nop 7" ::: "memory");
 #pragma unroll
@@ -1081,36 +1181,46 @@
                 float* rop = RO2 + ((size_t)d * MT + 16 * rc) * 512 + h * 64 + 16 * vs + vl;
                 f32x4 oacc = {0.f, 0.f, 0.f, 0.f};
 #pragma unroll
-                for (int s2 = 0; s2 < 2; ++s2) oacc = MFMA16(*(const LAS bf16x8*)(sl + 8192 + (s2 * 64 + lane) * 16), bfr[s2], oacc);
+                for (int s2 = 0; s2 < 2; ++s2) oacc = MFMA16(R.g[s2], bfr[s2], oacc);
+#pragma unroll
+                for (int kb = 0; kb < 4; ++kb) acc[kb] = R.h[kb];
+#pragma unroll
+                for (int s2 = 0; s2 < 2; ++s2)
+#pragma unroll
+                    for (int kb = 0; kb < 4; ++kb) acc[kb] = MFMA16(R.m[kb][s2], bfr[s2], acc[kb]);
+                __builtin_amdgcn_sched_barrier(0);
+                { const int c1 = cc + 1 < RW_NCK ? cc + 1 : RW_NCK - 1; RW_LDS_LOAD(R, c1); }
 #pragma unroll
                 for (int reg = 0; reg < 4; ++reg) { const int i = 4 * q + reg; rop[(size_t)(d ? 15 - i : i) * 512] = oacc[reg]; }
-#pragma unroll
-                for (int kb = 0; kb < 4; ++kb) {
-                    f32x4 a = *(const LAS f32x4*)(sl + 10240 + (kb * 64 + lane) * 16);
-#pragma unroll
-                    for (int s2 = 0; s2 < 2; ++s2) a = MFMA16(*(const LAS bf16x8*)(sl + ((kb * 2 + s2) * 64 + lane) * 16), bfr[s2], a);
-                    acc[kb] = a;
-                }
-            }
-            asm volatile("s_waitcnt lgkmcnt(0)" ::: "memory"); __builtin_amdgcn_s_barrier(); asm volatile("" ::: "memory");
-        }
+                RW_BAR();
+            }
+        }
+#undef RW_LDS_LOAD
+#undef RW_LOADER_STEP
+#undef RW_BAR
         asm volatile("s_waitcnt vmcnt(0)" ::: "memory");
-#undef RW_DMA
+#undef RW_PIECE
     }
 }
 __device__ __forceinline__ void phase_rw_finish(Ctx& C, int l, int w0, int nw, int rows) {
     const float* VV = WSP(float, OFF_VV); const float* GS = WSP(float, OFF_GS); const float* RO = WSP(float, OFF_RO); const float* BON = WSP(float, OFF_BON); const float* RO2 = WSP(float, OFF_RO2);
     bf16_t* YB = WSP(bf16_t, OFF_YB) + (size_t)1 * MT * 512;
-    const int e = C.lane;
-    for (int uidx = w0; uidx < rows * 8; uidx += nw) {
-        const int r = uidx >> 3, h = uidx & 7, c = h * 64 + e;
-        const float o = (RO[(size_t)r * 512 + c] + RO[((size_t)MT + r) * 512 + c]) + (RO2[(size_t)r * 512 + c] + RO2[((size_t)MT + r) * 512 + c]);
-        const float mu = wave_sum_fast(o) * (1.0f / 64.0f);
-        const float dv = o - mu;
-        const float var = wave_sum_fast(dv * dv) * (1.0f / 64.0f);
-        const float on = dv * rsqrtf(var + RW_GN_EPS) * C.ka->in[I_RWLNW][l * 512 + c] + C.ka->in[I_RWLNB][l * 512 + c];
-        const float y = (on + (BON[(size_t)r * 8 + h] + BON[((size_t)MT + r) * 8 + h]) * VV[(size_t)r * 512 + c]) * GS[(size_t)r * 512 + c];
-        YB[(size_t)r * 512 + c] = (bf16_t)f2bf(y);
+    const int li = C.lane & 15, g = C.lane >> 4;
+    for (int uidx = w0; uidx < rows * 2; uidx += nw) {
+        const int r = uidx >> 1, h = (uidx & 1) * 4 + g, c = h * 64 + 4 * li;
+        const f32x4 a0 = *(const f32x4*)(RO + (size_t)r * 512 + c), a1 = *(const f32x4*)(RO + ((size_t)MT + r) * 512 + c);
+        const f32x4 b0 = *(const f32x4*)(RO2 + (size_t)r * 512 + c), b1 = *(const f32x4*)(RO2 + ((size_t)MT + r) * 512 + c);
+        const f32x4 vv = *(const f32x4*)(VV + (size_t)r * 512 + c), gs = *(const f32x4*)(GS + (size_t)r * 512 + c);
+        const f32x4 lw = *(const f32x4*)(C.ka->in[I_RWLNW] + l * 512 + c), lb = *(const f32x4*)(C.ka->in[I_RWLNB] + l * 512 + c);
+        const float bon = BON[(size_t)r * 8 + h] + BON[((size_t)MT + r) * 8 + h];
+        const f32x4 o = (a0 + a1) + (b0 + b1);
+        const float mu = row16_sum((o.x + o.y) + (o.z + o.w)) * (1.0f / 64.0f);
+        const f32x4 dv = o - mu;
+        const float var = row16_sum((dv.x * dv.x + dv.y * dv.y) + (dv.z * dv.z + dv.w * dv.w)) * (1.0f / 64.0f);
+        const float rs = rsqrtf(var + RW_GN_EPS);
+        const f32x4 y = ((dv * rs) * lw + lb + vv * bon) * gs;
+        uint2 w; w.x = pk2(y.x, y.y); w.y = pk2(y.z, y.w);
+        *(uint2*)(YB + (size_t)r * 512 + c) = w;
     }
 }
 
@@ -1273,11 +1383,11 @@
     }
 }
 
-__device__ __forceinline__ void phase_combine(Ctx& C, int rows) {
+__device__ __forceinline__ void phase_combine(Ctx& C, int row_lo, int row_hi) {
     const bf16_t* PROJ = WSP(bf16_t, OFF_P32); bf16_t* MG = WSP(bf16_t, OFF_H);
-    const size_t n8 = (size_t)rows * D / 8;
+    const size_t n8 = (size_t)(row_hi - row_lo) * D / 8;
     for (size_t i = (size_t)C.bid * NT + C.tid; i < n8; i += (size_t)C.G * NT) {
-        const size_t r = i / (D / 8), c8 = i % (D / 8);
+        const size_t r = row_lo + i / (D / 8), c8 = i % (D / 8);
         float a[8];
 #pragma unroll
         for (int j = 0; j < 8; ++j) a[j] = 0.f;
@@ -1326,25 +1436,25 @@
         const int pb = PH_PRO + l * PH_PER_LAYER;
         if (LEN(0) && IN(pb + 0)) { relaunder(C); if (l > 0) phase_convert(C, l, 127 - 21, C.bid, C.G); phase_norm(C, l, C.ka->in[I_NF1] + (size_t)l * D, 0, l > 0 ? 22 : 0, MT, l == 0 ? 1 : 0); } SEAM(pb + 0);
         if (LEN(1) && IN(pb + 1)) { relaunder(C);
-            pg8::Gemm g{WSP(bf16_t, OFF_H), WSP(bf16_t, OFF_WI1), 1 << 20, 0};
+            pg8::Gemm g = pg8::mkgemm(WSP(bf16_t, OFF_H), WSP(bf16_t, OFF_WI1));
             pg8::StaticOrder S; S.init(MT, 2 * DFF, C.G, C.bid);
             pg8::EpiSwiGLU E{WSP(bf16_t, OFF_G)};
             pg8::gemm_phase<pg8::EpiSwiGLU, true, true, pg8::StaticOrder, D, D, D, 0>(C.lds, g, S, E, C.tid);
             if (PROBE_MODE == 3) { pg8::gemm_phase<pg8::EpiSwiGLU, true, true, pg8::StaticOrder, D, D, D, 0>(C.lds, g, S, E, C.tid); }
         } SEAM(pb + 1);
         if (LEN(2) && IN(pb + 2)) { relaunder(C);
-            { pg8::Gemm g{WSP(bf16_t, OFF_G), WSP(bf16_t, OFF_WO1), 1 << 20, 0};
+            { pg8::Gemm g = pg8::mkgemm(WSP(bf16_t, OFF_G), WSP(bf16_t, OFF_WO1));
               pg8::StaticOrder S; S.init(SEQ, D, C.G, C.bid);
               pg8::EpiResid<true> E{WSP(float, OFF_X), mod_ptr(C, l, 0, 2), mod_ptr(C, l, 1, 2), nullptr, l == 0 ? C.ka->in[I_X] : WSP(float, OFF_X)};
               pg8::gemm_phase<pg8::EpiResid<true>, true, true, pg8::StaticOrder, DFF, DFF, DFF, 0>(C.lds, g, S, E, C.tid); }
-            { relaunder(C); pg8::Gemm g{WSP(bf16_t, OFF_G), WSP(bf16_t, OFF_WO1), 1 << 20, 0};
+            { relaunder(C); pg8::Gemm g = pg8::mkgemm(WSP(bf16_t, OFF_G), WSP(bf16_t, OFF_WO1));
               pg8::SplitOrder S{SEQ / 256, D / 256, 22, C.G, C.bid};
               pg8::EpiPart<true> E{WSP(float, OFF_P32), mod_ptr(C, l, 1, 2)};
               pg8::gemm_phase<pg8::EpiPart<true>, true, true, pg8::SplitOrder, 256, DFF, DFF, 256>(C.lds, g, S, E, C.tid); }
         } SEAM(pb + 2);
         if (LEN(3) && IN(pb + 3)) { relaunder(C); phase_norm(C, l, C.ka->in[I_NMIX] + (size_t)l * D, 3, 22, MT, l == 0 ? 2 : 0); } SEAM(pb + 3);
         if (LEN(4) && IN(pb + 4)) { relaunder(C);
-            pg8::Gemm g{WSP(bf16_t, OFF_H), WSP(bf16_t, OFF_WIN), 1 << 20, 0};
+            pg8::Gemm g = pg8::mkgemm(WSP(bf16_t, OFF_H), WSP(bf16_t, OFF_WIN));
             pg8::StaticOrder S; S.init(MT, PTOT, C.G, C.bid);
             pg8::EpiWin E{WSP(float, OFF_P32), WSP(bf16_t, OFF_PA), WSP(bf16_t, OFF_GL), 0};
             pg8::gemm_phase<pg8::EpiWin, true, true, pg8::StaticOrder, D, D, D, 0>(C.lds, g, S, E, C.tid);
@@ -1375,39 +1485,46 @@
         if (LEN(7) && IN(pb + 7)) { relaunder(C); phase_hg_C(C, l, C.bid, C.G, l == DEPTH - 1 ? SEQ / 64 : NCH); phase_rw_finish(C, l, C.bid * NWAVES + C.wave, C.G * NWAVES, l == DEPTH - 1 ? SEQ : MT);
         } SEAM(pb + 7);
         if (LEN(8) && IN(pb + 8)) { relaunder(C);
-            pg8::Gemm g{WSP(bf16_t, OFF_YB), WSP(bf16_t, OFF_WBR), 8, (size_t)MT * 512};
-            pg8::StaticOrder S; S.init(l == DEPTH - 1 ? SEQ : MT, 4 * D, C.G, C.bid);
-            pg8::EpiMerge E{WSP(bf16_t, OFF_GL), WSP(bf16_t, OFF_P32)};
-            pg8::gemm_phase<pg8::EpiMerge, true, true, pg8::StaticOrder, 512, 512, 512, 0>(C.lds, g, S, E, C.tid);
-            if (PROBE_MODE == 3) { pg8::gemm_phase<pg8::EpiMerge, true, true, pg8::StaticOrder, 512, 512, 512, 0>(C.lds, g, S, E, C.tid); }
-        } SEAM(pb + 8);
-        if (LEN(9) && IN(pb + 9)) { relaunder(C); phase_combine(C, l == DEPTH - 1 ? SEQ : MT); } SEAM(pb + 9);
+            { pg8::Gemm g = pg8::mkgemm(WSP(bf16_t, OFF_YB), WSP(bf16_t, OFF_WBR)); g.a_kgs = (size_t)MT * 512 * 2;
+              pg8::StaticOrder S; S.init(SEQ, D, C.G, C.bid);
+              pg8::EpiMergeF E{WSP(bf16_t, OFF_GL), WSP(bf16_t, OFF_H)};
+              pg8::gemm_phase<pg8::EpiMergeF, true, true, pg8::StaticOrder, 4 * 512, 512, 4 * 512, 0, 8>(C.lds, g, S, E, C.tid);
+              if (PROBE_MODE == 4) { pg8::gemm_phase<pg8::EpiMergeF, true, true, pg8::StaticOrder, 4 * 512, 512, 4 * 512, 0, 8>(C.lds, g, S, E, C.tid); } }
+            if (l < DEPTH - 1) { relaunder(C);
+              pg8::Gemm g = pg8::mkgemm(WSP(bf16_t, OFF_YB), WSP(bf16_t, OFF_WBR)); g.a_div = 8; g.a_gstride = (size_t)MT * 512; g.b_mod = 8; g.b_gcol = 512;
+              pg8::SplitOrder S{SEQ / 256, 32, 1, C.G, C.bid};
+              pg8::EpiMerge E{WSP(bf16_t, OFF_GL), WSP(bf16_t, OFF_P32)};
+              pg8::gemm_phase<pg8::EpiMerge, true, true, pg8::SplitOrder, 512, 512, 4 * 512, 0>(C.lds, g, S, E, C.tid); }
+        }
+        if (l < DEPTH - 1) { SEAM(pb + 8); }
+        if (l < DEPTH - 1) { if (LEN(9) && IN(pb + 9)) { relaunder(C); phase_combine(C, SEQ, MT); } }
+        SEAM(pb + 9);
         if (LEN(10) && IN(pb + 10)) { relaunder(C);
-            { pg8::Gemm g{WSP(bf16_t, OFF_H), WSP(bf16_t, OFF_WOUT), 1 << 20, 0};
+            { pg8::Gemm g = pg8::mkgemm(WSP(bf16_t, OFF_H), WSP(bf16_t, OFF_WOUT));
               pg8::StaticOrder S; S.init(SEQ, D, C.G, C.bid);
               pg8::EpiResid<false> E{WSP(float, OFF_X), mod_ptr(C, l, 0, 5), mod_ptr(C, l, 1, 5), nullptr, WSP(float, OFF_X)};
               pg8::gemm_phase<pg8::EpiResid<false>, true, true, pg8::StaticOrder, D, D, D, 0>(C.lds, g, S, E, C.tid); }
             if (l < DEPTH - 1) { relaunder(C);
-              pg8::Gemm g{WSP(bf16_t, OFF_H), WSP(bf16_t, OFF_WOUT), 1 << 20, 0};
+              pg8::Gemm g = pg8::mkgemm(WSP(bf16_t, OFF_H), WSP(bf16_t, OFF_WOUT));
               pg8::SplitOrder S{SEQ / 256, D / 256, 8, C.G, C.bid};
               pg8::EpiPart<false> E{WSP(float, OFF_P32), mod_ptr(C, l, 1, 5)};
               pg8::gemm_phase<pg8::EpiPart<false>, true, true, pg8::SplitOrder, 256, D, D, 256>(C.lds, g, S, E, C.tid); }
         } SEAM(pb + 10);
         if (LEN(11) && IN(pb + 11)) { relaunder(C); phase_norm(C, l, C.ka->in[I_NF2] + (size_t)l * D, 6, l < DEPTH - 1 ? 8 : 0, l == DEPTH - 1 ? SEQ : MT, 0); } SEAM(pb + 11);
         if (LEN(12) && IN(pb + 12)) { relaunder(C);
-            pg8::Gemm g{WSP(bf16_t, OFF_H), WSP(bf16_t, OFF_WI2), 1 << 20, 0};
+            pg8::Gemm g = pg8::mkgemm(WSP(bf16_t, OFF_H), WSP(bf16_t, OFF_WI2));
             pg8::StaticOrder S; S.init(l == DEPTH - 1 ? SEQ : MT, 2 * DFF, C.G, C.bid);
             pg8::EpiSwiGLU E{WSP(bf16_t, OFF_G)};
             pg8::gemm_phase<pg8::EpiSwiGLU, true, true, pg8::StaticOrder, D, D, D, 0>(C.lds, g, S, E, C.tid);
             if (PROBE_MODE == 3) { pg8::gemm_phase<pg8::EpiSwiGLU, true, true, pg8::StaticOrder, D, D, D, 0>(C.lds, g, S, E, C.tid); }
         } SEAM(pb + 12);
         if (LEN(13) && IN(pb + 13)) { relaunder(C);
-            { pg8::Gemm g{WSP(bf16_t, OFF_G), WSP(bf16_t, OFF_WO2), 1 << 20, 0};
+            { pg8::Gemm g = pg8::mkgemm(WSP(bf16_t, OFF_G), WSP(bf16_t, OFF_WO2));
               pg8::StaticOrder S; S.init(SEQ, D, C.G, C.bid);
               pg8::EpiResid<true> E{WSP(float, OFF_X), mod_ptr(C, l, 0, 8), mod_ptr(C, l, 1, 8), l == DEPTH - 1 ? C.out : nullptr, WSP(float, OFF_X)};
               pg8::gemm_phase<pg8::EpiResid<true>, true, true, pg8::StaticOrder, DFF, DFF, DFF, 0>(C.lds, g, S, E, C.tid); }
             if (l < DEPTH - 1) { relaunder(C);
-              pg8::Gemm g{WSP(bf16_t, OFF_G), WSP(bf16_t, OFF_WO2), 1 << 20, 0};
+              pg8::Gemm g = pg8::mkgemm(WSP(bf16_t, OFF_G), WSP(bf16_t, OFF_WO2));
               pg8::SplitOrder S{SEQ / 256, D / 256, 22, C.G, C.bid};
               pg8::EpiPart<true> E{WSP(float, OFF_P32), mod_ptr(C, l, 1, 8)};
               pg8::gemm_phase<pg8::EpiPart<true>, true, true, pg8::SplitOrder, 256, DFF, DFF, 256>(C.lds, g, S, E, C.tid); }
```

Result: faster. 5.186 ms (-10.6%).
